# Optimization experiments

Measured on AMD Instinct MI355X. Metric: run time of the kernel, lower is better.

## Reference

```python
import jax, jax.numpy as jnp
from jax import lax


D_MODEL = 2048
BATCH = 4
SEQ = 4096
DEPTH = 4

N_MIXERS = 2
N_POOL_LAYERS = (DEPTH + N_MIXERS - 1) // N_MIXERS
N_LRU_LAYERS = DEPTH // N_MIXERS
POOL_WINDOWS = (2, 4, 8, 16)
POOL_GROUPS = 4
POOL_GROUP_DIM = D_MODEL // POOL_GROUPS
LRU_WIDTH = D_MODEL
LRU_HEADS = 16
LRU_HEAD_DIM = LRU_WIDTH // LRU_HEADS
CONV_WIDTH = 4
LRU_C = 8.0
FFN_DIM = 256 * ((8 * D_MODEL // 3 + 255) // 256)
MEM_LEN = 256
XATTN_HEADS = 4
XATTN_HEAD_DIM = D_MODEL // XATTN_HEADS
MACARON_WEIGHT = 0.5
EPS = 1e-6


def rmsnorm(x, g):
    xf = x.astype(jnp.float32)
    y = xf * lax.rsqrt(jnp.mean(xf * xf, axis=-1, keepdims=True) + EPS)
    return (y * g.astype(jnp.float32)).astype(x.dtype)


def swiglu(u, w_gate, w_up, w_down):
    return (jax.nn.silu(u @ w_gate) * (u @ w_up)) @ w_down


def pool_mixer(u, w_group, scale):
    b, s, d = u.shape
    uf = u.astype(jnp.float32).reshape(b, s, POOL_GROUPS, POOL_GROUP_DIM)
    cs = jnp.concatenate([jnp.zeros((b, 1, POOL_GROUPS, POOL_GROUP_DIM), jnp.float32),
                          jnp.cumsum(uf, axis=1)], axis=1)
    pos = jnp.arange(1, s + 1, dtype=jnp.float32)[None, :, None]
    outs = []
    for g, w in enumerate(POOL_WINDOWS):
        c = cs[:, :, g]
        lower = jnp.concatenate([jnp.zeros((b, w - 1, POOL_GROUP_DIM), jnp.float32),
                                 c[:, :s + 1 - w]], axis=1)
        count = jnp.minimum(pos, float(w))
        outs.append((c[:, 1:] - lower) / count - uf[:, :, g])
    pooled = jnp.stack(outs, axis=2).astype(u.dtype)
    y = jnp.einsum('bsgi,gij->bsgj', pooled, w_group).reshape(b, s, d)
    return y * scale


def rglru_block(u, w_in, conv_w, conv_b, w_a, b_a, w_x, b_x, lam, w_out):
    b, s, _ = u.shape
    proj = u @ w_in
    gate, xr = proj[..., :LRU_WIDTH], proj[..., LRU_WIDTH:]
    xp = jnp.pad(xr, ((0, 0), (CONV_WIDTH - 1, 0), (0, 0)))
    xc = conv_b
    for k in range(CONV_WIDTH):
        xc = xc + xp[:, k:k + s] * conv_w[k]
    xh = xc.reshape(b, s, LRU_HEADS, LRU_HEAD_DIM)
    r = jax.nn.sigmoid((jnp.einsum('bshi,hij->bshj', xh, w_a).reshape(b, s, LRU_WIDTH) + b_a).astype(jnp.float32))
    ig = jax.nn.sigmoid((jnp.einsum('bshi,hij->bshj', xh, w_x).reshape(b, s, LRU_WIDTH) + b_x).astype(jnp.float32))
    log_a = -LRU_C * r * jax.nn.softplus(-lam.astype(jnp.float32))
    a = jnp.exp(log_a)
    bterm = jnp.sqrt(-jnp.expm1(2.0 * log_a)) * ig * xc.astype(jnp.float32)

    def combine(lhs, rhs):
        a1, b1 = lhs
        a2, b2 = rhs
        return a1 * a2, a2 * b1 + b2

    _, h = lax.associative_scan(combine, (a, bterm), axis=1)
    y = h.astype(u.dtype) * jax.nn.gelu(gate)
    return y @ w_out


def mem_cross_attention(u, m, w_q, w_k, w_v, w_o):
    b, s, d = u.shape
    ml = m.shape[1]
    q = (u @ w_q).reshape(b, s, XATTN_HEADS, XATTN_HEAD_DIM)
    k = (m @ w_k).reshape(b, ml, XATTN_HEADS, XATTN_HEAD_DIM)
    v = (m @ w_v).reshape(b, ml, XATTN_HEADS, XATTN_HEAD_DIM)
    scores = jnp.einsum('bshd,bmhd->bhsm', q, k).astype(jnp.float32) * (XATTN_HEAD_DIM ** -0.5)
    p = jax.nn.softmax(scores, axis=-1).astype(v.dtype)
    o = jnp.einsum('bhsm,bmhd->bshd', p, v).reshape(b, s, d)
    return o @ w_o


def setup_inputs(seed: int = 0) -> dict:
    key = jax.random.key(seed)
    ks = jax.random.split(key, 26)
    f32 = jnp.float32

    def nrm(k, shape, fan_in):
        return jax.random.normal(k, shape, f32) * (fan_in ** -0.5)

    def gain(k, shape):
        return 1.0 + 0.02 * jax.random.normal(k, shape, f32)

    a8 = jax.random.uniform(ks[16], (N_LRU_LAYERS, LRU_WIDTH), f32, 0.9, 0.999)
    s_lam = a8 ** (1.0 / LRU_C)
    lru_lambda = jnp.log(s_lam) - jnp.log1p(-s_lam)
    return {
        'x': jax.random.normal(ks[0], (BATCH, SEQ, D_MODEL), f32),
        'mem': jax.random.normal(ks[1], (BATCH, MEM_LEN, D_MODEL), f32),
        'ffn_norm': gain(ks[2], (DEPTH, 2, D_MODEL)),
        'w_ffn_gate': nrm(ks[3], (DEPTH, 2, D_MODEL, FFN_DIM), D_MODEL),
        'w_ffn_up': nrm(ks[4], (DEPTH, 2, D_MODEL, FFN_DIM), D_MODEL),
        'w_ffn_down': nrm(ks[5], (DEPTH, 2, FFN_DIM, D_MODEL), FFN_DIM),
        'mix_norm': gain(ks[6], (DEPTH, D_MODEL)),
        'pool_w': nrm(ks[7], (N_POOL_LAYERS, POOL_GROUPS, POOL_GROUP_DIM, POOL_GROUP_DIM), POOL_GROUP_DIM),
        'pool_scale': gain(ks[8], (N_POOL_LAYERS, D_MODEL)),
        'lru_w_in': nrm(ks[9], (N_LRU_LAYERS, D_MODEL, 2 * LRU_WIDTH), D_MODEL),
        'lru_conv_w': nrm(ks[10], (N_LRU_LAYERS, CONV_WIDTH, LRU_WIDTH), CONV_WIDTH),
        'lru_conv_b': 0.01 * jax.random.normal(ks[11], (N_LRU_LAYERS, LRU_WIDTH), f32),
        'lru_w_a': nrm(ks[12], (N_LRU_LAYERS, LRU_HEADS, LRU_HEAD_DIM, LRU_HEAD_DIM), LRU_HEAD_DIM),
        'lru_b_a': 0.01 * jax.random.normal(ks[13], (N_LRU_LAYERS, LRU_WIDTH), f32),
        'lru_w_x': nrm(ks[14], (N_LRU_LAYERS, LRU_HEADS, LRU_HEAD_DIM, LRU_HEAD_DIM), LRU_HEAD_DIM),
        'lru_b_x': 0.01 * jax.random.normal(ks[15], (N_LRU_LAYERS, LRU_WIDTH), f32),
        'lru_lambda': lru_lambda,
        'lru_w_out': nrm(ks[17], (N_LRU_LAYERS, LRU_WIDTH, D_MODEL), LRU_WIDTH),
        'xattn_norm': gain(ks[18], (DEPTH, D_MODEL)),
        'mem_norm': gain(ks[19], (D_MODEL,)),
        'w_q': nrm(ks[20], (DEPTH, D_MODEL, D_MODEL), D_MODEL),
        'w_k': nrm(ks[21], (DEPTH, D_MODEL, D_MODEL), D_MODEL),
        'w_v': nrm(ks[22], (DEPTH, D_MODEL, D_MODEL), D_MODEL),
        'w_o': nrm(ks[23], (DEPTH, D_MODEL, D_MODEL), D_MODEL),
        'final_norm': gain(ks[24], (D_MODEL,)),
    }


def reference(x, mem, ffn_norm, w_ffn_gate, w_ffn_up, w_ffn_down, mix_norm, pool_w, pool_scale,
              lru_w_in, lru_conv_w, lru_conv_b, lru_w_a, lru_b_a, lru_w_x, lru_b_x, lru_lambda,
              lru_w_out, xattn_norm, mem_norm, w_q, w_k, w_v, w_o, final_norm):
    m = rmsnorm(mem, mem_norm)
    h = x
    for i in range(DEPTH):
        h = h + MACARON_WEIGHT * swiglu(rmsnorm(h, ffn_norm[i, 0]), w_ffn_gate[i, 0], w_ffn_up[i, 0], w_ffn_down[i, 0])
        u = rmsnorm(h, mix_norm[i])
        j = i // N_MIXERS
        if i % N_MIXERS == 0:
            h = h + pool_mixer(u, pool_w[j], pool_scale[j])
        else:
            h = h + rglru_block(u, lru_w_in[j], lru_conv_w[j], lru_conv_b[j], lru_w_a[j], lru_b_a[j],
                                lru_w_x[j], lru_b_x[j], lru_lambda[j], lru_w_out[j])
        h = h + mem_cross_attention(rmsnorm(h, xattn_norm[i]), m, w_q[i], w_k[i], w_v[i], w_o[i])
        h = h + MACARON_WEIGHT * swiglu(rmsnorm(h, ffn_norm[i, 1]), w_ffn_gate[i, 1], w_ffn_up[i, 1], w_ffn_down[i, 1])
    return rmsnorm(h, final_norm)
```

## Files before the change

### kernel.hip

```cpp
#include <hip/hip_runtime.h>
#include <cstdio>
#include <cstdint>

#ifndef MK_SINGLE
#define MK_SINGLE 1
#endif

#define LAS __attribute__((address_space(3)))
#define GAS __attribute__((address_space(1)))
typedef unsigned short bf16_t;
typedef short bf16x8 __attribute__((ext_vector_type(8)));
typedef float f32x4 __attribute__((ext_vector_type(4)));
typedef float f32x2 __attribute__((ext_vector_type(2)));
typedef unsigned u32x4 __attribute__((ext_vector_type(4)));
typedef unsigned u32x2 __attribute__((ext_vector_type(2)));
typedef GAS unsigned gu32;
#define LDS_WAIT() asm volatile("s_waitcnt lgkmcnt(0)" ::: "memory")
#define VM_WAIT() asm volatile("s_waitcnt vmcnt(0)" ::: "memory")

__device__ __forceinline__ unsigned cvt_pk_bf16(float lo, float hi) { unsigned r; asm volatile("v_cvt_pk_bf16_f32 %0, %1, %2" : "=v"(r) : "v"(lo), "v"(hi)); return r; }
__device__ __forceinline__ float wave_sum(float v) {
#pragma unroll
    for (int o = 1; o < 64; o <<= 1) v += __shfl_xor(v, o);
    return v;
}
__device__ __forceinline__ float fast_sigmoid(float x) { return __builtin_amdgcn_rcpf(1.0f + __builtin_amdgcn_exp2f(-1.44269504089f * x)); }

constexpr int BATCH = 4, SEQ = 4096, D = 2048, DEPTH = 4, FF = 5632, MEML = 256, NH = 4, HD = 512, LH = 16;
constexpr int M = BATCH * SEQ;
constexpr int MM = BATCH * MEML;
constexpr float EPS = 1e-6f;

namespace pg8 {
constexpr int BM = 256, BK = 64, HALF = 128, HTB = HALF * BK * 2, STAGE_BYTES = 8 * HTB, NXCD = 8, WGM = 8;
__host__ __device__ __forceinline__ int lds_byte(int r, int c) { const int st = (r >> 4) * 2 + (c >> 5), rr = r & 15, cc = c & 31, ob = rr * 64 + cc * 2; return st * 1024 + (ob ^ (((ob >> 9) & 1) << 5)); }
__host__ __device__ __forceinline__ void stage_rc(int b, int& R, int& C) { const int st = b / 1024, sb = b % 1024, swz = sb ^ (((sb >> 9) & 1) << 5); R = (st >> 1) * 16 + swz / 64; C = (st & 1) * 32 + (swz % 64) / 2; }
__host__ __device__ __forceinline__ int perm32(int rho) { const int n = rho >> 4, i = rho & 15; return 8 * (i >> 2) + 4 * n + (i & 3); }

struct Unit { int pm, pn; const char* a; const char* b; };

template <int MR, int NC, int K_, int LDA, int LDB, int APM, int APN, int ASH, int BPN, int BPM, int BSH>
struct Sched {
    static constexpr int K = K_, lda = LDA, ldb = LDB;
    const char* A; const char* B; int G, c;
    __device__ __forceinline__ bool next(int i, Unit& u) const {
        constexpr int nM = MR / BM, nN = NC / BM, nwg = nM * nN;
        const int L = i * G + c; if (L >= nwg) return false;
        int wgid = L; { constexpr int q = nwg / NXCD, r = nwg % NXCD; const int xcd = wgid % NXCD, off = wgid / NXCD; wgid = (xcd < r ? xcd * (q + 1) : r * (q + 1) + (xcd - r) * q) + off; }
        constexpr int nig = WGM * nN; const int gid = wgid / nig, fm = gid * WGM, gsz = (nM - fm) < WGM ? (nM - fm) : WGM;
        u.pm = fm + ((wgid % nig) % gsz); u.pn = (wgid % nig) / gsz;
        u.a = A + (size_t)u.pm * APM + (size_t)(u.pn >> ASH) * APN; u.b = B + (size_t)u.pn * BPN + (size_t)(u.pm >> BSH) * BPM; return true;
    }
};

__device__ __forceinline__ float row_rstd(const float* part, int row, int fq) {
    const f32x4* p = (const f32x4*)(part + (size_t)row * 32 + fq * 8);
    const f32x4 a = p[0], b = p[1];
    float s = ((a.x + a.y) + (a.z + a.w)) + ((b.x + b.y) + (b.z + b.w));
    s += __shfl_xor(s, 16); s += __shfl_xor(s, 32);
    return rsqrtf(s * (1.0f / 2048.0f) + EPS);
}

struct EpiSwiGLU {
    static constexpr bool PERM = true, AFTER_DRAIN = false;
    bf16_t* O; const float* part;
    __device__ __forceinline__ void operator()(const f32x4 (&acc)[2][2][4][2], const Unit& u, int wr, int wc, int fr, int fq) const {
        const int row0 = u.pm * BM + wr * 64 + fr, col0 = u.pn * HALF + wc * 32 + 8 * fq;
#pragma unroll
        for (int ai = 0; ai < 2; ++ai)
#pragma unroll
            for (int m = 0; m < 4; ++m) { const int row = row0 + ai * HALF + m * 16; const float rs = row_rstd(part, row, fq);
                float o[8];
#pragma unroll
                for (int n = 0; n < 2; ++n)
#pragma unroll
                    for (int j = 0; j < 4; ++j) { const float g = acc[ai][0][m][n][j] * rs, up = acc[ai][1][m][n][j] * rs; o[n * 4 + j] = g * fast_sigmoid(g) * up; }
                u32x4 w; w.x = cvt_pk_bf16(o[0], o[1]); w.y = cvt_pk_bf16(o[2], o[3]); w.z = cvt_pk_bf16(o[4], o[5]); w.w = cvt_pk_bf16(o[6], o[7]);
                *(u32x4*)(O + (size_t)row * FF + col0) = w; }
    }
};
struct EpiResid {
    static constexpr bool PERM = true, AFTER_DRAIN = false;
    float* h; bf16_t* hb; float* part; float alpha;
    __device__ __forceinline__ void operator()(const f32x4 (&acc)[2][2][4][2], const Unit& u, int wr, int wc, int fr, int fq) const {
        const int row0 = u.pm * BM + wr * 64 + fr, col0 = u.pn * BM + wc * 32 + 8 * fq;
#pragma unroll
        for (int ai = 0; ai < 2; ++ai)
#pragma unroll
            for (int m = 0; m < 4; ++m) { const int row = row0 + ai * HALF + m * 16; float* hp = h + (size_t)row * D + col0; bf16_t* bp = hb + (size_t)row * D + col0; float ss = 0.f;
#pragma unroll
                for (int bj = 0; bj < 2; ++bj) { f32x4 x0 = *(const f32x4*)(hp + bj * HALF), x1 = *(const f32x4*)(hp + bj * HALF + 4);
                    x0 = x0 + acc[ai][bj][m][0] * alpha; x1 = x1 + acc[ai][bj][m][1] * alpha;
                    *(f32x4*)(hp + bj * HALF) = x0; *(f32x4*)(hp + bj * HALF + 4) = x1;
                    u32x4 w; w.x = cvt_pk_bf16(x0[0], x0[1]); w.y = cvt_pk_bf16(x0[2], x0[3]); w.z = cvt_pk_bf16(x1[0], x1[1]); w.w = cvt_pk_bf16(x1[2], x1[3]);
                    *(u32x4*)(bp + bj * HALF) = w;
                    ss += ((x0[0] * x0[0] + x0[1] * x0[1]) + (x0[2] * x0[2] + x0[3] * x0[3])) + ((x1[0] * x1[0] + x1[1] * x1[1]) + (x1[2] * x1[2] + x1[3] * x1[3])); }
                ss += __shfl_xor(ss, 16); ss += __shfl_xor(ss, 32);
                if (fq == 0) part[(size_t)row * 32 + u.pn * 4 + wc] = ss;
                if (m & 1) asm volatile("" ::: "memory"); }
    }
};
struct EpiRowScale {
    static constexpr bool PERM = true, AFTER_DRAIN = false;
    bf16_t* O; int ldo; const float* part;
    __device__ __forceinline__ void operator()(const f32x4 (&acc)[2][2][4][2], const Unit& u, int wr, int wc, int fr, int fq) const {
        const int row0 = u.pm * BM + wr * 64 + fr, col0 = u.pn * BM + wc * 32 + 8 * fq;
#pragma unroll
        for (int ai = 0; ai < 2; ++ai)
#pragma unroll
            for (int m = 0; m < 4; ++m) { const int row = row0 + ai * HALF + m * 16; const float rs = row_rstd(part, row, fq); bf16_t* rp = O + (size_t)row * ldo + col0;
#pragma unroll
                for (int bj = 0; bj < 2; ++bj) { const f32x4 v0 = acc[ai][bj][m][0] * rs, v1 = acc[ai][bj][m][1] * rs;
                    u32x4 w; w.x = cvt_pk_bf16(v0[0], v0[1]); w.y = cvt_pk_bf16(v0[2], v0[3]); w.z = cvt_pk_bf16(v1[0], v1[1]); w.w = cvt_pk_bf16(v1[2], v1[3]);
                    *(u32x4*)(rp + bj * HALF) = w; } }
    }
};
struct EpiPlain {
    static constexpr bool PERM = true, AFTER_DRAIN = false;
    bf16_t* O; int ldo;
    __device__ __forceinline__ void operator()(const f32x4 (&acc)[2][2][4][2], const Unit& u, int wr, int wc, int fr, int fq) const {
        const int row0 = u.pm * BM + wr * 64 + fr, col0 = u.pn * BM + wc * 32 + 8 * fq;
#pragma unroll
        for (int ai = 0; ai < 2; ++ai)
#pragma unroll
            for (int m = 0; m < 4; ++m) { bf16_t* rp = O + (size_t)(row0 + ai * HALF + m * 16) * ldo + col0;
#pragma unroll
                for (int bj = 0; bj < 2; ++bj) { const f32x4 v0 = acc[ai][bj][m][0], v1 = acc[ai][bj][m][1];
                    u32x4 w; w.x = cvt_pk_bf16(v0[0], v0[1]); w.y = cvt_pk_bf16(v0[2], v0[3]); w.z = cvt_pk_bf16(v1[0], v1[1]); w.w = cvt_pk_bf16(v1[2], v1[3]);
                    *(u32x4*)(rp + bj * HALF) = w; } }
    }
};
struct EpiLruIn {
    static constexpr bool PERM = true, AFTER_DRAIN = false;
    bf16_t* gg; float* xr; const float* part;
    __device__ __forceinline__ void operator()(const f32x4 (&acc)[2][2][4][2], const Unit& u, int wr, int wc, int fr, int fq) const {
        const int row0 = u.pm * BM + wr * 64 + fr; const bool isg = u.pn < 8; const int col0 = (isg ? u.pn : u.pn - 8) * BM + wc * 32 + 8 * fq;
#pragma unroll
        for (int ai = 0; ai < 2; ++ai)
#pragma unroll
            for (int m = 0; m < 4; ++m) { const int row = row0 + ai * HALF + m * 16; const float rs = row_rstd(part, row, fq);
#pragma unroll
                for (int bj = 0; bj < 2; ++bj) { const f32x4 v0 = acc[ai][bj][m][0] * rs, v1 = acc[ai][bj][m][1] * rs;
                    if (isg) { float o[8];
#pragma unroll
                        for (int j = 0; j < 8; ++j) { const float x = j < 4 ? v0[j] : v1[j - 4]; o[j] = x * fast_sigmoid(1.5957691216f * (x + 0.044715f * x * x * x)); }
                        u32x4 w; w.x = cvt_pk_bf16(o[0], o[1]); w.y = cvt_pk_bf16(o[2], o[3]); w.z = cvt_pk_bf16(o[4], o[5]); w.w = cvt_pk_bf16(o[6], o[7]);
                        *(u32x4*)(gg + (size_t)row * D + col0 + bj * HALF) = w; }
                    else { float* xp = xr + (size_t)row * D + col0 + bj * HALF; *(f32x4*)xp = v0; *(f32x4*)(xp + 4) = v1; } } }
    }
};
struct EpiGates {
    static constexpr bool PERM = true, AFTER_DRAIN = false;
    float* A; float* Bt; const float* xc; const float* ba; const float* bx; const float* sp8;
    __device__ __forceinline__ void operator()(const f32x4 (&acc)[2][2][4][2], const Unit& u, int wr, int wc, int fr, int fq) const {
        const int row0 = u.pm * BM + wr * 64 + fr, c0 = u.pn * HALF + wc * 32 + 8 * fq;
        f32x4 bav[2], bxv[2], spv[2];
#pragma unroll
        for (int n = 0; n < 2; ++n) { bav[n] = *(const f32x4*)(ba + c0 + 4 * n); bxv[n] = *(const f32x4*)(bx + c0 + 4 * n); spv[n] = *(const f32x4*)(sp8 + c0 + 4 * n); }
#pragma unroll
        for (int ai = 0; ai < 2; ++ai)
#pragma unroll
            for (int m = 0; m < 4; ++m) { const int row = row0 + ai * HALF + m * 16; const float* xp = xc + (size_t)row * D + c0;
#pragma unroll
                for (int n = 0; n < 2; ++n) { const f32x4 xv = *(const f32x4*)(xp + 4 * n); f32x4 av, bv;
#pragma unroll
                    for (int j = 0; j < 4; ++j) { const float r = fast_sigmoid(acc[ai][0][m][n][j] + bav[n][j]), ig = fast_sigmoid(acc[ai][1][m][n][j] + bxv[n][j]);
                        const float la = -r * spv[n][j], t = 2.0f * la;
                        const float a = __builtin_amdgcn_exp2f(1.44269504089f * la);
                        const float ser = -t * (1.0f + 0.5f * t * (1.0f + (1.0f / 3.0f) * t * (1.0f + 0.25f * t * (1.0f + 0.2f * t * (1.0f + (1.0f / 6.0f) * t)))));
                        const float om = t > -0.3f ? ser : 1.0f - __builtin_amdgcn_exp2f(1.44269504089f * t);
                        av[j] = a; bv[j] = sqrtf(om) * ig * xv[j]; }
                    *(f32x4*)(A + (size_t)row * D + c0 + 4 * n) = av; *(f32x4*)(Bt + (size_t)row * D + c0 + 4 * n) = bv; }
                if (m & 1) asm volatile("" ::: "memory"); }
    }
};
struct EpiSoftmax {
    static constexpr bool PERM = true, AFTER_DRAIN = true;
    bf16_t* P;
    __device__ __forceinline__ void fused(f32x4 (&acc)[2][2][4][2], const Unit& u, int wr, int wc, int fr, int fq, LAS unsigned char* lds, int wid, int lane) const {
        LAS float* X = (LAS float*)lds; LAS float* Y = (LAS float*)(lds + 4096);
#pragma unroll
        for (int ai = 0; ai < 2; ++ai)
#pragma unroll
            for (int m = 0; m < 4; ++m) { float mx = -3.0e38f;
#pragma unroll
                for (int bj = 0; bj < 2; ++bj)
#pragma unroll
                    for (int n = 0; n < 2; ++n) { const f32x4 x = acc[ai][bj][m][n]; mx = fmaxf(mx, fmaxf(fmaxf(x[0], x[1]), fmaxf(x[2], x[3]))); }
                mx = fmaxf(mx, __shfl_xor(mx, 16)); mx = fmaxf(mx, __shfl_xor(mx, 32));
                if (fq == 0) X[(ai * HALF + wr * 64 + m * 16 + fr) * 4 + wc] = mx; }
        LDS_WAIT(); __builtin_amdgcn_s_barrier(); asm volatile("" ::: "memory");
#pragma unroll
        for (int ai = 0; ai < 2; ++ai)
#pragma unroll
            for (int m = 0; m < 4; ++m) { const int r = ai * HALF + wr * 64 + m * 16 + fr; const f32x4 v = *(const LAS f32x4*)(X + r * 4);
                const float mx = fmaxf(fmaxf(v[0], v[1]), fmaxf(v[2], v[3])) * 1.44269504089f; float s = 0.f;
#pragma unroll
                for (int bj = 0; bj < 2; ++bj)
#pragma unroll
                    for (int n = 0; n < 2; ++n)
#pragma unroll
                        for (int j = 0; j < 4; ++j) { const float p = __builtin_amdgcn_exp2f(acc[ai][bj][m][n][j] * 1.44269504089f - mx); acc[ai][bj][m][n][j] = p; s += p; }
                s += __shfl_xor(s, 16); s += __shfl_xor(s, 32);
                if (fq == 0) Y[r * 4 + wc] = s; }
        LDS_WAIT(); __builtin_amdgcn_s_barrier(); asm volatile("" ::: "memory");
#pragma unroll
        for (int ai = 0; ai < 2; ++ai)
#pragma unroll
            for (int m = 0; m < 4; ++m) { const int r = ai * HALF + wr * 64 + m * 16 + fr; const f32x4 v = *(const LAS f32x4*)(Y + r * 4);
                const float inv = 1.0f / ((v[0] + v[1]) + (v[2] + v[3])); bf16_t* rp = P + (size_t)(u.pm * BM + r) * 1024 + u.pn * BM + wc * 32 + 8 * fq;
#pragma unroll
                for (int bj = 0; bj < 2; ++bj) { const f32x4 v0 = acc[ai][bj][m][0] * inv, v1 = acc[ai][bj][m][1] * inv;
                    u32x4 w; w.x = cvt_pk_bf16(v0[0], v0[1]); w.y = cvt_pk_bf16(v0[2], v0[3]); w.z = cvt_pk_bf16(v1[0], v1[1]); w.w = cvt_pk_bf16(v1[2], v1[3]);
                    *(u32x4*)(rp + bj * HALF) = w; } }
    }
};

template <class Epi, bool ALIGN_EPI, class SchedT>
__device__ __forceinline__ void gemm_phase(LAS unsigned char* lds, const SchedT& S, const Epi& E) {
    int tid_ = threadIdx.x; asm volatile("" : "+v"(tid_));
    const int tid = tid_, wid = __builtin_amdgcn_readfirstlane(tid >> 6), lane = tid & 63, wr = wid >> 2, wc = wid & 3, fr = lane & 15, fq = lane >> 4;
    constexpr int K = SchedT::K, nt = K / BK;
    static_assert(K % 128 == 0 && K >= 256, "K multiple of 128, >= 256");
    unsigned voffA[2], voffB[2];
#pragma unroll
    for (int i = 0; i < 2; ++i) { int R, C; stage_rc(tid * 16 + i * 8192, R, C); const int Rb = Epi::PERM ? ((R & ~31) + perm32(R & 31)) : R;
        voffA[i] = (unsigned)(R * SchedT::lda + C) * 2u; voffB[i] = (unsigned)(Rb * SchedT::ldb + C) * 2u; }
    constexpr size_t kstep = (size_t)(BK * 2);
    constexpr size_t hstepA = (size_t)HALF * SchedT::lda * 2, hstepB = (size_t)HALF * SchedT::ldb * 2;
    const unsigned ldsw = (unsigned)wid * 1024u;
    const int aoff = lds_byte(wr * 64 + fr, fq * 8), boff = lds_byte(wc * 32 + fr, fq * 8);
#define PG8_SA(b, h) (((b) * 2 + (h)) * HTB)
#define PG8_SB(b, h) ((4 + (b) * 2 + (h)) * HTB)
#define PG8_STAGE(bufoff, gbase, voff) do { _Pragma("unroll") for (int _i = 0; _i < 2; ++_i) \
        __builtin_amdgcn_global_load_lds((const unsigned*)((const char*)(gbase) + (voff)[_i]), (LAS unsigned*)(lds + (bufoff) + ldsw + _i * 8192), 16, 0, 0); } while (0)
#define PG8_LDA(dst, b, h) do { _Pragma("unroll") for (int m = 0; m < 4; ++m) _Pragma("unroll") for (int k = 0; k < 2; ++k) dst[m][k] = *(const LAS bf16x8*)(lds + PG8_SA(b, h) + aoff + m * 2048 + k * 1024); } while (0)
#define PG8_LDB(dst, b, h) do { _Pragma("unroll") for (int n = 0; n < 2; ++n) _Pragma("unroll") for (int k = 0; k < 2; ++k) dst[n][k] = *(const LAS bf16x8*)(lds + PG8_SB(b, h) + boff + n * 2048 + k * 1024); } while (0)
#define PG8_MMA(ai, bj, At, Bt) do { __builtin_amdgcn_s_setprio(1); _Pragma("unroll") for (int m = 0; m < 4; ++m) _Pragma("unroll") for (int n = 0; n < 2; ++n) _Pragma("unroll") for (int k = 0; k < 2; ++k) \
        acc[ai][bj][m][n] = __builtin_amdgcn_mfma_f32_16x16x32_bf16(Bt[n][k], At[m][k], acc[ai][bj][m][n], 0, 0, 0); __builtin_amdgcn_s_setprio(0); } while (0)
#define PG8_WAIT_V(n) asm volatile("s_waitcnt vmcnt(" #n ")" ::: "memory")
#define PG8_WAIT_L(n) asm volatile("s_waitcnt lgkmcnt(" #n ")" ::: "memory")
#define PG8_BAR __builtin_amdgcn_s_barrier()
#define PG8_SCHED __builtin_amdgcn_sched_barrier(0)
    Unit cur, nxt; int ui = 0;
    if (!S.next(0, cur)) return;
    f32x4 acc[2][2][4][2];
#pragma unroll
    for (int a = 0; a < 2; ++a)
#pragma unroll
        for (int b = 0; b < 2; ++b)
#pragma unroll
            for (int m = 0; m < 4; ++m)
#pragma unroll
                for (int n = 0; n < 2; ++n) acc[a][b][m][n] = (f32x4){0.f, 0.f, 0.f, 0.f};
    bf16x8 At[4][2], B0[2][2], B1[2][2];
    const char* cA = cur.a; const char* cB = cur.b;
    PG8_STAGE(PG8_SB(0, 0), cB, voffB); PG8_STAGE(PG8_SB(0, 1), cB + hstepB, voffB); PG8_STAGE(PG8_SA(0, 0), cA, voffA); PG8_STAGE(PG8_SA(0, 1), cA + hstepA, voffA);
    if (wr == 1) PG8_BAR;
    PG8_WAIT_V(2); PG8_BAR;
    PG8_STAGE(PG8_SB(1, 0), cB + kstep, voffB); PG8_STAGE(PG8_SA(1, 0), cA + kstep, voffA); PG8_STAGE(PG8_SB(1, 1), cB + hstepB + kstep, voffB);
    PG8_WAIT_V(6); PG8_BAR;
    for (;;) {
        const bool has_next = S.next(ui + 1, nxt);
        const char* nA = has_next ? nxt.a : cA; const char* nB = has_next ? nxt.b : cB;
#pragma unroll 1
        for (int t = 0; t < nt; t += 2) {
            const bool last = (t == nt - 2);
            const char* a1 = cA + (size_t)(t + 1) * kstep;
            const char* a2 = last ? nA : cA + (size_t)(t + 2) * kstep; const char* b2 = last ? nB : cB + (size_t)(t + 2) * kstep;
            const char* a3 = a2 + kstep; const char* b3 = b2 + kstep;
            PG8_LDB(B0, 0, 0); PG8_LDB(B1, 0, 1); PG8_SCHED; PG8_LDA(At, 0, 0); PG8_STAGE(PG8_SA(1, 1), a1 + hstepA, voffA);
            PG8_WAIT_V(8); PG8_WAIT_L(0); PG8_BAR; PG8_MMA(0, 0, At, B0); PG8_MMA(0, 1, At, B1); PG8_BAR; PG8_SCHED;
            PG8_LDA(At, 0, 1); PG8_STAGE(PG8_SB(0, 0), b2, voffB); PG8_STAGE(PG8_SB(0, 1), b2 + hstepB, voffB); PG8_STAGE(PG8_SA(0, 0), a2, voffA);
            PG8_WAIT_V(8); PG8_WAIT_L(0); PG8_BAR; PG8_MMA(1, 0, At, B0); PG8_MMA(1, 1, At, B1); PG8_BAR; PG8_SCHED;
            PG8_LDB(B0, 1, 0); PG8_LDB(B1, 1, 1); PG8_SCHED; PG8_LDA(At, 1, 0); PG8_STAGE(PG8_SA(0, 1), a2 + hstepA, voffA);
            PG8_WAIT_V(8); PG8_WAIT_L(0); PG8_BAR; PG8_MMA(0, 0, At, B0); PG8_MMA(0, 1, At, B1); PG8_BAR; PG8_SCHED;
            PG8_LDA(At, 1, 1); PG8_STAGE(PG8_SB(1, 0), b3, voffB); PG8_STAGE(PG8_SB(1, 1), b3 + hstepB, voffB); PG8_STAGE(PG8_SA(1, 0), a3, voffA);
            PG8_WAIT_V(8); PG8_WAIT_L(0); PG8_BAR; PG8_MMA(1, 0, At, B0); PG8_MMA(1, 1, At, B1); PG8_BAR; PG8_SCHED;
        }
        if constexpr (ALIGN_EPI) { if (wr == 0) PG8_BAR; }
        if constexpr (!Epi::AFTER_DRAIN) { E(acc, cur, wr, wc, fr, fq); }
        if (!has_next) break;
#pragma unroll
        for (int a = 0; a < 2; ++a)
#pragma unroll
            for (int b = 0; b < 2; ++b)
#pragma unroll
                for (int m = 0; m < 4; ++m)
#pragma unroll
                    for (int n = 0; n < 2; ++n) acc[a][b][m][n] = (f32x4){0.f, 0.f, 0.f, 0.f};
        cur = nxt; cA = nA; cB = nB; ++ui;
        if constexpr (ALIGN_EPI) { if (wr == 1) PG8_BAR; }
    }
    PG8_WAIT_V(0);
    if constexpr (!ALIGN_EPI) { if (wr == 0) PG8_BAR; }
    PG8_BAR;
    if constexpr (Epi::AFTER_DRAIN) { E.fused(acc, cur, wr, wc, fr, fq, lds, wid, lane); }
#undef PG8_SA
#undef PG8_SB
#undef PG8_STAGE
#undef PG8_LDA
#undef PG8_LDB
#undef PG8_MMA
#undef PG8_WAIT_V
#undef PG8_WAIT_L
#undef PG8_BAR
#undef PG8_SCHED
}
}

constexpr size_t MiB = 1u << 20;
constexpr size_t WS_CTL = 0, CTL_ZERO_BYTES = 1 * MiB;
constexpr size_t WS_SP = 1 * MiB;
constexpr size_t WS_CHA = 2 * MiB, WS_CHB = 4 * MiB;
constexpr size_t WS_PART = 6 * MiB;
constexpr size_t WS_MB = 8 * MiB;
constexpr size_t WS_KALL = 12 * MiB;
constexpr size_t WS_VTALL = 28 * MiB;
constexpr size_t WS_WGU = 48 * MiB;
constexpr size_t WS_WD = 400 * MiB;
constexpr size_t WS_WQ = 576 * MiB, WS_WK = 608 * MiB, WS_WV = 640 * MiB, WS_WO = 672 * MiB;
constexpr size_t WS_WIN = 704 * MiB;
constexpr size_t WS_WOUT = 736 * MiB;
constexpr size_t WS_WP = 752 * MiB;
constexpr size_t WS_WGATE = 756 * MiB;
constexpr size_t WS_HB = 760 * MiB;
constexpr size_t WS_ACT = 824 * MiB;
constexpr size_t WS_S = 1000 * MiB;
constexpr size_t WS_Q = WS_S, WS_P = WS_S + 64 * MiB, WS_O = WS_S + 96 * MiB;
constexpr size_t WS_POOLED = WS_S;
constexpr size_t WS_GG = WS_S, WS_XC32 = WS_S + 64 * MiB, WS_BT = WS_S + 192 * MiB, WS_XCB = WS_S + 320 * MiB;
constexpr size_t WS_XR = WS_ACT;
constexpr size_t WS_END = WS_S + 384 * MiB;
constexpr int CW_BAR = 4096;
constexpr int LDS_BYTES = 147456, MISC_OFF = LDS_BYTES - 512;

#define XB_TMO      128
#define XB_XCNT(j)  (256  + 64 * (j))
#define XB_XSUB(j)  (1280 + 64 * (j))
#define XB_XGEN(j)  (2304 + 64 * (j))
#define XB_TOP      3328
#define XB_TOPGEN   3392
#define XCD_BAR_WORDS 3456
#define XB_SPIN_CAP (1u << 18)
__device__ __forceinline__ unsigned xb_ld(unsigned* p)              { return __hip_atomic_load(p, __ATOMIC_RELAXED, __HIP_MEMORY_SCOPE_AGENT); }
__device__ __forceinline__ unsigned xb_add(unsigned* p, unsigned v) { return __hip_atomic_fetch_add(p, v, __ATOMIC_RELAXED, __HIP_MEMORY_SCOPE_AGENT); }
__device__ __forceinline__ unsigned xb_xcc_id() { return (unsigned)__builtin_amdgcn_s_getreg((3 << 11) | 20) & 0xFu; }
#define XB_SPIN(cond, bar) do { unsigned _sp = 0; while (cond) { __builtin_amdgcn_s_sleep(1); \
    if ((++_sp & 255u) == 0u) { if (xb_ld(&(bar)[XB_TMO])) break; if (_sp > XB_SPIN_CAP) { atomicAdd(&(bar)[XB_TMO], 1u); break; } } } } while (0)
struct XcdBarrier { unsigned* bar; unsigned x; volatile LAS unsigned* st; };
__device__ __forceinline__ XcdBarrier xcd_barrier_post(unsigned* bar, volatile LAS unsigned* st) {
    XcdBarrier b; b.bar = bar; b.x = xb_xcc_id(); b.st = st;
    if (threadIdx.x == 0) (void)xb_add(&bar[XB_XCNT(b.x)], 1u);
    return b;
}
__device__ __forceinline__ void xcd_barrier_complete(unsigned* bar, unsigned x, unsigned& nloc, unsigned& nx) {
    const unsigned G = gridDim.x * gridDim.y * gridDim.z;
    unsigned sum, cnt, mine, sp = 0u;
    for (;;) {
        sum = 0u; cnt = 0u; mine = 0u;
#pragma unroll
        for (unsigned j = 0; j < 16; ++j) { const unsigned c = xb_ld(&bar[XB_XCNT(j)]); sum += c; cnt += (c > 0u) ? 1u : 0u; mine = (j == x) ? c : mine; }
        if (sum == G) break;
        __builtin_amdgcn_s_sleep(1);
        if ((++sp & 255u) == 0u) { if (xb_ld(&bar[XB_TMO])) break; if (sp > XB_SPIN_CAP) { atomicAdd(&bar[XB_TMO], 1u); break; } }
    }
    nloc = mine > 0u ? mine : 1u; nx = cnt > 0u ? cnt : 1u;
}
__device__ __forceinline__ void xcd_barrier(const XcdBarrier& b) {
    asm volatile("s_waitcnt vmcnt(0)" ::: "memory");
    __syncthreads();
    if (threadIdx.x == 0) {
        unsigned* bar = b.bar;
        __builtin_amdgcn_s_waitcnt(0);
        unsigned nloc = b.st[0], nx = b.st[1];
        if (nloc == 0u) { xcd_barrier_complete(bar, b.x, nloc, nx); b.st[0] = nloc; b.st[1] = nx; }
        const unsigned old = xb_add(&bar[XB_XSUB(b.x)], 1u);
        const unsigned gen = old / nloc;
        if (old + 1u == (gen + 1u) * nloc) {
            __builtin_amdgcn_fence(__ATOMIC_RELEASE, "agent");
            asm volatile("s_waitcnt vmcnt(0)" ::: "memory");
            const unsigned og = xb_add(&bar[XB_TOP], 1u);
            const unsigned tg = og / nx;
            if (og + 1u == (tg + 1u) * nx) xb_add(&bar[XB_TOPGEN], 1u);
            else XB_SPIN(xb_ld(&bar[XB_TOPGEN]) == tg, bar);
            __builtin_amdgcn_fence(__ATOMIC_ACQUIRE, "agent");
            xb_add(&bar[XB_XGEN(b.x)], 1u);
            asm volatile("s_waitcnt vmcnt(0)" ::: "memory");
        } else {
            XB_SPIN(xb_ld(&bar[XB_XGEN(b.x)]) == gen, bar);
            __builtin_amdgcn_fence(__ATOMIC_ACQUIRE, "agent");
            asm volatile("s_waitcnt vmcnt(0)" ::: "memory");
        }
    }
    __syncthreads();
}

__device__ __forceinline__ void tr_item(const float* src, int ldw, bf16_t* dst, int ldd, const float* ks, const float* ns, float sc, bf16_t* dstz, LAS float* scr, int lane) {
    f32x4 v[16];
    const float* s0 = src + (size_t)(lane >> 4) * ldw + (lane & 15) * 4;
#pragma unroll
    for (int i = 0; i < 16; ++i) v[i] = *(const f32x4*)(s0 + (size_t)(4 * i) * ldw);
#pragma unroll
    for (int i = 0; i < 16; ++i) { LAS float* p = scr + ((lane >> 4) + 4 * i) * 65 + (lane & 15) * 4; p[0] = v[i][0]; p[1] = v[i][1]; p[2] = v[i][2]; p[3] = v[i][3]; }
    LDS_WAIT(); asm volatile("" ::: "memory");
    const int c = lane & 7;
    f32x4 k0v = (f32x4){sc, sc, sc, sc}, k1v = k0v;
    if (ks) { k0v = *(const f32x4*)(ks + 8 * c) * sc; k1v = *(const f32x4*)(ks + 8 * c + 4) * sc; }
#pragma unroll
    for (int j = 0; j < 8; ++j) { const int n = (lane >> 3) + 8 * j; const LAS float* s = scr + (8 * c) * 65 + n; const float nsv = ns ? ns[n] : 1.0f;
        u32x4 o; o.x = cvt_pk_bf16(s[0 * 65] * k0v[0] * nsv, s[1 * 65] * k0v[1] * nsv); o.y = cvt_pk_bf16(s[2 * 65] * k0v[2] * nsv, s[3 * 65] * k0v[3] * nsv);
        o.z = cvt_pk_bf16(s[4 * 65] * k1v[0] * nsv, s[5 * 65] * k1v[1] * nsv); o.w = cvt_pk_bf16(s[6 * 65] * k1v[2] * nsv, s[7 * 65] * k1v[3] * nsv);
        *(u32x4*)(dst + (size_t)n * ldd + 8 * c) = o;
        if (dstz) *(u32x4*)(dstz + (size_t)n * ldd + 8 * c) = (u32x4){0u, 0u, 0u, 0u}; }
    LDS_WAIT(); asm volatile("" ::: "memory");
}

struct Args { const float* in[25]; float* out; unsigned char* ws; int step, phase; };

__device__ __forceinline__ void prologue(const Args& args, LAS unsigned char* lds, int lane, int wave, int bx, int G) {
    unsigned char* ws = args.ws;
    LAS float* scr = (LAS float*)(lds + wave * 16640);
    const int gw = bx * 8 + wave, NGW = G * 8;
    constexpr int I_GU = 32 * 88, N_GU = 16 * I_GU, I_D = 88 * 32, N_D = 8 * I_D, I_SQ = 32 * 32, N_SQ = 16 * I_SQ, I_IN = 32 * 64, N_IN = 2 * I_IN, I_OUT = 32 * 32, N_OUT = 2 * I_OUT,
                  I_P = 8 * 8, N_P = 8 * I_P, I_G = 4, N_G = 64 * I_G, NITEMS = N_GU + N_D + N_SQ + N_IN + N_OUT + N_P + N_G;
    for (int it = gw; it < NITEMS; it += NGW) {
        int r = it; const float* src; int ldw; bf16_t* dst; int ldd; const float* ks = nullptr; const float* ns = nullptr; float sc = 1.0f; bf16_t* dstz = nullptr;
        if (r < N_GU) { const int mat = r / I_GU, item = r % I_GU, lw = mat >> 1, up = mat & 1, k0 = (item / 88) * 64, n0 = (item % 88) * 64;
            src = (up ? args.in[4] : args.in[3]) + (size_t)lw * D * FF + (size_t)k0 * FF + n0; ldw = FF;
            dst = (bf16_t*)(ws + WS_WGU) + (size_t)lw * (2 * FF) * D + (size_t)(256 * (n0 >> 7) + (n0 & 127) + up * 128) * D + k0; ldd = D; ks = args.in[2] + lw * D + k0; }
        else if ((r -= N_GU) < N_D) { const int lw = r / I_D, item = r % I_D, k0 = (item / 32) * 64, n0 = (item % 32) * 64;
            src = args.in[5] + (size_t)lw * FF * D + (size_t)k0 * D + n0; ldw = D; dst = (bf16_t*)(ws + WS_WD) + (size_t)lw * D * FF + (size_t)n0 * FF + k0; ldd = FF; }
        else if ((r -= N_D) < N_SQ) { const int mat = r / I_SQ, item = r % I_SQ, which = mat >> 2, L = mat & 3, k0 = (item / 32) * 64, n0 = (item % 32) * 64;
            src = (which == 0 ? args.in[20] : which == 1 ? args.in[21] : which == 2 ? args.in[22] : args.in[23]) + (size_t)L * D * D + (size_t)k0 * D + n0; ldw = D;
            dst = (bf16_t*)(ws + (which == 0 ? WS_WQ : which == 1 ? WS_WK : which == 2 ? WS_WV : WS_WO)) + (size_t)L * D * D + (size_t)n0 * D + k0; ldd = D;
            if (which == 0) { ks = args.in[18] + L * D + k0; sc = 0.04419417382415922f; } }
        else if ((r -= N_SQ) < N_IN) { const int j = r / I_IN, item = r % I_IN, k0 = (item / 64) * 64, n0 = (item % 64) * 64;
            src = args.in[9] + (size_t)j * D * 4096 + (size_t)k0 * 4096 + n0; ldw = 4096; dst = (bf16_t*)(ws + WS_WIN) + (size_t)j * 4096 * D + (size_t)n0 * D + k0; ldd = D; ks = args.in[6] + (2 * j + 1) * D + k0; }
        else if ((r -= N_IN) < N_OUT) { const int j = r / I_OUT, item = r % I_OUT, k0 = (item / 32) * 64, n0 = (item % 32) * 64;
            src = args.in[17] + (size_t)j * D * D + (size_t)k0 * D + n0; ldw = D; dst = (bf16_t*)(ws + WS_WOUT) + (size_t)j * D * D + (size_t)n0 * D + k0; ldd = D; }
        else if ((r -= N_OUT) < N_P) { const int mat = r / I_P, item = r % I_P, j = mat >> 2, g = mat & 3, k0 = (item / 8) * 64, n0 = (item % 8) * 64;
            src = args.in[7] + (size_t)mat * 512 * 512 + (size_t)k0 * 512 + n0; ldw = 512; dst = (bf16_t*)(ws + WS_WP) + (size_t)j * D * 512 + (size_t)(g * 512 + n0) * 512 + k0; ldd = 512;
            ks = args.in[6] + (2 * j) * D + g * 512 + k0; ns = args.in[8] + j * D + g * 512 + n0; }
        else { r -= N_P; const int mat = r / I_G, item = r % I_G, j = mat >> 5, isx = (mat >> 4) & 1, hh = mat & 15, k0 = (item >> 1) * 64, n0 = (item & 1) * 64;
            src = (isx ? args.in[14] : args.in[12]) + (size_t)(j * 16 + hh) * 128 * 128 + (size_t)k0 * 128 + n0; ldw = 128;
            bf16_t* rowp = (bf16_t*)(ws + WS_WGATE) + (size_t)j * 4096 * 256 + (size_t)(hh * 256 + isx * 128 + n0) * 256;
            dst = rowp + (hh & 1) * 128 + k0; dstz = rowp + ((hh & 1) ^ 1) * 128 + k0; ldd = 256; }
        tr_item(src, ldw, dst, ldd, ks, ns, sc, dstz, scr, lane);
    }
    { const float* x = args.in[0]; float* h = args.out; bf16_t* hb = (bf16_t*)(ws + WS_HB); float* part = (float*)(ws + WS_PART);
      for (int row = gw; row < M; row += NGW) { const f32x4* xr = (const f32x4*)(x + (size_t)row * D) + lane; f32x4 v[8]; float ss = 0.f;
#pragma unroll
          for (int j = 0; j < 8; ++j) { v[j] = xr[64 * j]; ss += (v[j][0] * v[j][0] + v[j][1] * v[j][1]) + (v[j][2] * v[j][2] + v[j][3] * v[j][3]); }
          ss = wave_sum(ss);
          f32x4* hr = (f32x4*)(h + (size_t)row * D) + lane; u32x2* br = (u32x2*)(hb + (size_t)row * D) + lane;
#pragma unroll
          for (int j = 0; j < 8; ++j) { hr[64 * j] = v[j]; u32x2 w; w.x = cvt_pk_bf16(v[j][0], v[j][1]); w.y = cvt_pk_bf16(v[j][2], v[j][3]); br[64 * j] = w; }
          if (lane < 32) part[(size_t)row * 32 + lane] = lane == 0 ? ss : 0.f; } }
    { const float* mem = args.in[1]; const float* g = args.in[19]; bf16_t* mb = (bf16_t*)(ws + WS_MB);
      for (int row = gw; row < MM; row += NGW) { const f32x4* xr = (const f32x4*)(mem + (size_t)row * D) + lane; f32x4 v[8]; float ss = 0.f;
#pragma unroll
          for (int j = 0; j < 8; ++j) { v[j] = xr[64 * j]; ss += (v[j][0] * v[j][0] + v[j][1] * v[j][1]) + (v[j][2] * v[j][2] + v[j][3] * v[j][3]); }
          const float rs = rsqrtf(wave_sum(ss) * (1.0f / 2048.0f) + EPS); u32x2* br = (u32x2*)(mb + (size_t)row * D) + lane;
#pragma unroll
          for (int j = 0; j < 8; ++j) { const f32x4 gv = *((const f32x4*)g + lane + 64 * j); const f32x4 o = v[j] * rs * gv; u32x2 w; w.x = cvt_pk_bf16(o[0], o[1]); w.y = cvt_pk_bf16(o[2], o[3]); br[64 * j] = w; } } }
    { const float* lam = args.in[16]; float* sp = (float*)(ws + WS_SP);
      for (int i = gw * 64 + lane; i < 2 * D; i += NGW * 64) { const float z = -lam[i]; sp[i] = 8.0f * (fmaxf(z, 0.f) + log1pf(expf(-fabsf(z)))); } }
}

constexpr int PD = 256 * D * 2;
typedef pg8::Sched<M,      2 * FF,  D,   D,    D,      PD,            0,       0,   PD,             0,                0> ShGU;
typedef pg8::Sched<M,      D,       FF,  FF,   FF,     256 * FF * 2,  0,       0,   256 * FF * 2,   0,                0> ShDown;
typedef pg8::Sched<M,      D,       512, D,    512,    PD,            512 * 2, 1,   256 * 512 * 2,  0,                0> ShPool;
typedef pg8::Sched<M,      2 * D,   D,   D,    D,      PD,            0,       0,   PD,             0,                0> ShLruIn;
typedef pg8::Sched<M,      2 * D,   256, D,    256,    PD,            256 * 2, 1,   256 * 256 * 2,  0,                0> ShGates;
typedef pg8::Sched<M,      D,       D,   D,    D,      PD,            0,       0,   PD,             0,                0> ShDD;
typedef pg8::Sched<M,      NH*MEML, HD,  D,    4 * D,  PD,            HD * 2,  0,   HD * 2,         256 * 4 * D * 2,  4> ShScore;
typedef pg8::Sched<M,      D,       256, 1024, MM,     256 * 1024 * 2, 256 * 2, 1,  256 * MM * 2,   256 * 2,          4> ShPV;
typedef pg8::Sched<MM,     4 * D,   D,   D,    D,      PD,            0,       0,   PD,             0,                0> ShK;
typedef pg8::Sched<4 * D,  MM,      D,   D,    D,      PD,            0,       0,   PD,             0,                0> ShV;

#define PHASE_VARS() int tid = threadIdx.x; asm volatile("" : "+v"(tid)); unsigned char* ws = args.ws; asm volatile("" : "+s"(ws)); float* h = args.out; asm volatile("" : "+s"(h)); \
    bf16_t* hb = (bf16_t*)(ws + WS_HB); float* part = (float*)(ws + WS_PART); (void)tid; (void)h; (void)hb; (void)part
__global__ void __launch_bounds__(512, 2) mk_fwd(Args args) {
    extern __shared__ __attribute__((aligned(16))) unsigned char lds_raw[];
    LAS unsigned char* lds = (LAS unsigned char*)lds_raw;
    const int G = gridDim.x, bx = blockIdx.x;
#if MK_SINGLE
    volatile LAS unsigned* MISC = (volatile LAS unsigned*)(lds + MISC_OFF);
    if (threadIdx.x < 32) MISC[threadIdx.x] = 0u;
    __syncthreads();
    XcdBarrier bar = xcd_barrier_post((unsigned*)(args.ws + WS_CTL) + CW_BAR, MISC + 8);
#define GRID_BAR() xcd_barrier(bar)
#define PH(k) true
    const int s_lo = 0, s_hi = 8; const bool do_pro = true, do_fin = true;
#else
#define GRID_BAR() do {} while (0)
#define PH(k) (args.phase == (k))
    const int s_lo = args.step, s_hi = (args.step >= 0 && args.step < 8) ? args.step + 1 : args.step; const bool do_pro = args.step == -1, do_fin = args.step == 8;
#endif

    if (do_pro) {
        if (PH(0)) { PHASE_VARS(); prologue(args, lds, tid & 63, __builtin_amdgcn_readfirstlane(tid >> 6), bx, G); GRID_BAR(); }
        if (PH(1)) {
            PHASE_VARS(); const int G2 = G / 2;
            if (bx < G2) { ShK S{(const char*)(ws + WS_MB), (const char*)(ws + WS_WK), G2, bx}; pg8::EpiPlain E{(bf16_t*)(ws + WS_KALL), 4 * D}; pg8::gemm_phase<pg8::EpiPlain, true>(lds, S, E); }
            else { ShV S{(const char*)(ws + WS_WV), (const char*)(ws + WS_MB), G - G2, bx - G2}; pg8::EpiPlain E{(bf16_t*)(ws + WS_VTALL), MM}; pg8::gemm_phase<pg8::EpiPlain, true>(lds, S, E); }
        }
    }
#pragma unroll 1
    for (int s = s_lo; s < s_hi; ++s) {
        const int L = s >> 1, lw = s;
        if (PH(0)) { PHASE_VARS(); ShGU S{(const char*)hb, (const char*)(ws + WS_WGU) + (size_t)lw * (2 * FF) * D * 2, G, bx};
            pg8::EpiSwiGLU E{(bf16_t*)(ws + WS_ACT), part};
            pg8::gemm_phase<pg8::EpiSwiGLU, true>(lds, S, E); GRID_BAR(); }
        if (PH(1)) { PHASE_VARS(); ShDown S{(const char*)(ws + WS_ACT), (const char*)(ws + WS_WD) + (size_t)lw * D * FF * 2, G, bx};
            pg8::EpiResid E{h, hb, part, 0.5f};
            pg8::gemm_phase<pg8::EpiResid, true>(lds, S, E); GRID_BAR(); }
        if ((s & 1) == 0) {
            const int j = L >> 1;
            if ((L & 1) == 0) {
                if (PH(2)) { PHASE_VARS(); bf16_t* pooled = (bf16_t*)(ws + WS_POOLED); LAS float* R = (LAS float*)lds;
                    for (int blk = bx; blk < M / 64; blk += G) { const int t0 = blk * 64, seq0 = (t0 / SEQ) * SEQ;
                        if (tid < 79) { const int row = t0 - 15 + tid; float rs = 0.f;
                            if (row >= seq0) { const f32x4* p = (const f32x4*)(part + (size_t)row * 32); float sacc = 0.f;
#pragma unroll
                                for (int q = 0; q < 8; ++q) { const f32x4 a = p[q]; sacc += (a[0] + a[1]) + (a[2] + a[3]); }
                                rs = rsqrtf(sacc * (1.0f / 2048.0f) + EPS); }
                            R[tid] = rs; }
                        __syncthreads();
                        const int w = 2 << (tid >> 7); const float* hc = h + 4 * tid; f32x4 S4 = (f32x4){0.f, 0.f, 0.f, 0.f};
                        for (int r = t0 - (w - 1); r < t0; ++r) if (r >= seq0) S4 = S4 + *(const f32x4*)(hc + (size_t)r * D) * R[r - t0 + 15];
#pragma unroll 4
                        for (int t = t0; t < t0 + 64; ++t) { const f32x4 uv = *(const f32x4*)(hc + (size_t)t * D) * R[t - t0 + 15]; S4 = S4 + uv; const int tt = t - seq0;
                            if (t > t0 && tt >= w) S4 = S4 - *(const f32x4*)(hc + (size_t)(t - w) * D) * R[t - w - t0 + 15];
                            const float ic = 1.0f / (float)(tt + 1 < w ? tt + 1 : w); const f32x4 o = S4 * ic - uv;
                            u32x2 pk; pk.x = cvt_pk_bf16(o[0], o[1]); pk.y = cvt_pk_bf16(o[2], o[3]); *(u32x2*)(pooled + (size_t)t * D + 4 * tid) = pk; }
                        __syncthreads(); }
                    GRID_BAR(); }
                if (PH(3)) { PHASE_VARS(); ShPool S{(const char*)(ws + WS_POOLED), (const char*)(ws + WS_WP) + (size_t)j * D * 512 * 2, G, bx};
                    pg8::EpiResid E{h, hb, part, 1.0f};
                    pg8::gemm_phase<pg8::EpiResid, true>(lds, S, E); GRID_BAR(); }
            } else {
                if (PH(2)) { PHASE_VARS(); ShLruIn S{(const char*)hb, (const char*)(ws + WS_WIN) + (size_t)j * 4096 * D * 2, G, bx};
                    pg8::EpiLruIn E{(bf16_t*)(ws + WS_GG), (float*)(ws + WS_XR), part};
                    pg8::gemm_phase<pg8::EpiLruIn, true>(lds, S, E); GRID_BAR(); }
                if (PH(3)) { PHASE_VARS(); const float* xr = (const float*)(ws + WS_XR); float* xc32 = (float*)(ws + WS_XC32); bf16_t* xcb = (bf16_t*)(ws + WS_XCB);
                    const float* cw = args.in[10] + (size_t)j * 4 * D + 4 * tid; const f32x4 w0 = *(const f32x4*)cw, w1 = *(const f32x4*)(cw + D), w2 = *(const f32x4*)(cw + 2 * D), w3 = *(const f32x4*)(cw + 3 * D);
                    const f32x4 cb = *(const f32x4*)(args.in[11] + (size_t)j * D + 4 * tid);
                    for (int blk = bx; blk < M / 64; blk += G) { const int t0 = blk * 64, seq0 = (t0 / SEQ) * SEQ; const float* xp = xr + 4 * tid; const f32x4 z = (f32x4){0.f, 0.f, 0.f, 0.f};
                        f32x4 x0 = t0 > seq0 ? *(const f32x4*)(xp + (size_t)(t0 - 3) * D) : z, x1 = t0 > seq0 ? *(const f32x4*)(xp + (size_t)(t0 - 2) * D) : z, x2 = t0 > seq0 ? *(const f32x4*)(xp + (size_t)(t0 - 1) * D) : z;
#pragma unroll 8
                        for (int t = t0; t < t0 + 64; ++t) { const f32x4 x3 = *(const f32x4*)(xp + (size_t)t * D); const f32x4 o = cb + x0 * w0 + x1 * w1 + x2 * w2 + x3 * w3;
                            *(f32x4*)(xc32 + (size_t)t * D + 4 * tid) = o; u32x2 pk; pk.x = cvt_pk_bf16(o[0], o[1]); pk.y = cvt_pk_bf16(o[2], o[3]); *(u32x2*)(xcb + (size_t)t * D + 4 * tid) = pk;
                            x0 = x1; x1 = x2; x2 = x3; } }
                    GRID_BAR(); }
                if (PH(4)) { PHASE_VARS(); ShGates S{(const char*)(ws + WS_XCB), (const char*)(ws + WS_WGATE) + (size_t)j * 4096 * 256 * 2, G, bx};
                    pg8::EpiGates E{(float*)(ws + WS_XR), (float*)(ws + WS_BT), (const float*)(ws + WS_XC32), args.in[13] + (size_t)j * D, args.in[15] + (size_t)j * D, (const float*)(ws + WS_SP) + (size_t)j * D};
                    pg8::gemm_phase<pg8::EpiGates, true>(lds, S, E); GRID_BAR(); }
                if (PH(5)) { PHASE_VARS(); const float* av = (const float*)(ws + WS_XR); const float* bv = (const float*)(ws + WS_BT); float* chA = (float*)(ws + WS_CHA); float* chB = (float*)(ws + WS_CHB);
                    for (int blk = bx; blk < M / 64; blk += G) { const int t0 = blk * 64; f32x4 Ap = (f32x4){1.f, 1.f, 1.f, 1.f}, Hs = (f32x4){0.f, 0.f, 0.f, 0.f};
#pragma unroll 8
                        for (int t = t0; t < t0 + 64; ++t) { const f32x4 a4 = *(const f32x4*)(av + (size_t)t * D + 4 * tid), b4 = *(const f32x4*)(bv + (size_t)t * D + 4 * tid); Hs = a4 * Hs + b4; Ap = Ap * a4; }
                        *(f32x4*)(chA + (size_t)blk * D + 4 * tid) = Ap; *(f32x4*)(chB + (size_t)blk * D + 4 * tid) = Hs; }
                    GRID_BAR(); }
                if (PH(6)) { PHASE_VARS(); const float* av = (const float*)(ws + WS_XR); const float* bv = (const float*)(ws + WS_BT); const float* chA = (const float*)(ws + WS_CHA); const float* chB = (const float*)(ws + WS_CHB);
                    const bf16_t* gg = (const bf16_t*)(ws + WS_GG); bf16_t* yb = (bf16_t*)(ws + WS_XCB);
                    for (int blk = bx; blk < M / 64; blk += G) { const int t0 = blk * 64, c0 = (blk / 64) * 64; f32x4 Hs = (f32x4){0.f, 0.f, 0.f, 0.f};
                        for (int c = c0; c < blk; ++c) { const f32x4 a4 = *(const f32x4*)(chA + (size_t)c * D + 4 * tid), b4 = *(const f32x4*)(chB + (size_t)c * D + 4 * tid); Hs = a4 * Hs + b4; }
#pragma unroll 8
                        for (int t = t0; t < t0 + 64; ++t) { const f32x4 a4 = *(const f32x4*)(av + (size_t)t * D + 4 * tid), b4 = *(const f32x4*)(bv + (size_t)t * D + 4 * tid); Hs = a4 * Hs + b4;
                            const u32x2 gk = *(const u32x2*)(gg + (size_t)t * D + 4 * tid);
                            const float g0 = __uint_as_float(gk.x << 16), g1 = __uint_as_float(gk.x & 0xffff0000u), g2 = __uint_as_float(gk.y << 16), g3 = __uint_as_float(gk.y & 0xffff0000u);
                            u32x2 pk; pk.x = cvt_pk_bf16(Hs[0] * g0, Hs[1] * g1); pk.y = cvt_pk_bf16(Hs[2] * g2, Hs[3] * g3); *(u32x2*)(yb + (size_t)t * D + 4 * tid) = pk; } }
                    GRID_BAR(); }
                if (PH(7)) { PHASE_VARS(); ShDD S{(const char*)(ws + WS_XCB), (const char*)(ws + WS_WOUT) + (size_t)j * D * D * 2, G, bx};
                    pg8::EpiResid E{h, hb, part, 1.0f};
                    pg8::gemm_phase<pg8::EpiResid, true>(lds, S, E); GRID_BAR(); }
            }
            if (PH(8)) { PHASE_VARS(); ShDD S{(const char*)hb, (const char*)(ws + WS_WQ) + (size_t)L * D * D * 2, G, bx};
                pg8::EpiRowScale E{(bf16_t*)(ws + WS_Q), D, part};
                pg8::gemm_phase<pg8::EpiRowScale, true>(lds, S, E); GRID_BAR(); }
            if (PH(9)) { PHASE_VARS(); ShScore S{(const char*)(ws + WS_Q), (const char*)(ws + WS_KALL) + (size_t)L * D * 2, G, bx};
                pg8::EpiSoftmax E{(bf16_t*)(ws + WS_P)};
                pg8::gemm_phase<pg8::EpiSoftmax, false>(lds, S, E); GRID_BAR(); }
            if (PH(10)) { PHASE_VARS(); ShPV S{(const char*)(ws + WS_P), (const char*)(ws + WS_VTALL) + (size_t)L * D * MM * 2, G, bx};
                pg8::EpiPlain E{(bf16_t*)(ws + WS_O), D};
                pg8::gemm_phase<pg8::EpiPlain, true>(lds, S, E); GRID_BAR(); }
            if (PH(11)) { PHASE_VARS(); ShDD S{(const char*)(ws + WS_O), (const char*)(ws + WS_WO) + (size_t)L * D * D * 2, G, bx};
                pg8::EpiResid E{h, hb, part, 1.0f};
                pg8::gemm_phase<pg8::EpiResid, true>(lds, S, E); GRID_BAR(); }
        }
    }
    if (do_fin) { PHASE_VARS(); const float* g = args.in[24]; const int lane = tid & 63, gw = bx * 8 + (tid >> 6), NGW = G * 8;
        for (int row = gw; row < M; row += NGW) { f32x4* xr = (f32x4*)(h + (size_t)row * D) + lane; f32x4 v[8]; float ss = 0.f;
#pragma unroll
            for (int jj = 0; jj < 8; ++jj) { v[jj] = xr[64 * jj]; ss += (v[jj][0] * v[jj][0] + v[jj][1] * v[jj][1]) + (v[jj][2] * v[jj][2] + v[jj][3] * v[jj][3]); }
            const float rs = rsqrtf(wave_sum(ss) * (1.0f / 2048.0f) + EPS);
#pragma unroll
            for (int jj = 0; jj < 8; ++jj) { const f32x4 gv = *((const f32x4*)g + lane + 64 * jj); xr[64 * jj] = v[jj] * rs * gv; } } }
}

extern "C" void kernel_launch(void* const* d_in, const int* in_sizes, int n_in, void* d_out, int out_size, void* d_ws, size_t ws_size, hipStream_t stream) {
    static int grid = 0;
    if (grid == 0) {
        if (n_in != 25 || in_sizes[0] != M * D || out_size != M * D || ws_size < WS_END) { fprintf(stderr, "kernel_launch: unexpected shapes (n_in %d, in0 %d, out %d, ws %zu, need %zu); nothing launched\n", n_in, n_in > 0 ? in_sizes[0] : -1, out_size, ws_size, (size_t)WS_END); grid = -1; return; }
        int dev = 0, cus = 0, per_cu = 0;
        if (hipGetDevice(&dev) != hipSuccess || hipDeviceGetAttribute(&cus, hipDeviceAttributeMultiprocessorCount, dev) != hipSuccess) { fprintf(stderr, "kernel_launch: device query failed\n"); grid = -1; return; }
        if (hipFuncSetAttribute((const void*)mk_fwd, hipFuncAttributeMaxDynamicSharedMemorySize, LDS_BYTES) != hipSuccess) { fprintf(stderr, "kernel_launch: hipFuncSetAttribute failed\n"); grid = -1; return; }
        if (hipOccupancyMaxActiveBlocksPerMultiprocessor(&per_cu, (const void*)mk_fwd, 512, LDS_BYTES) != hipSuccess || per_cu < 1) fprintf(stderr, "kernel_launch: occupancy query says %d\n", per_cu);
        (void)hipGetLastError();
        grid = cus;
        if (grid != 256) { fprintf(stderr, "kernel_launch: built for 256 CUs, found %d; nothing launched\n", cus); grid = -1; return; }
    }
    if (grid < 0) return;
    Args a{};
    for (int i = 0; i < 25; ++i) a.in[i] = (const float*)d_in[i];
    a.out = (float*)d_out; a.ws = (unsigned char*)d_ws;
#if MK_SINGLE
    if (hipMemsetAsync((char*)d_ws + WS_CTL, 0, CTL_ZERO_BYTES, stream) != hipSuccess) { fprintf(stderr, "kernel_launch: memset failed\n"); return; }
    a.step = 0; a.phase = 0;
    hipLaunchKernelGGL(mk_fwd, dim3(grid), dim3(512), LDS_BYTES, stream, a);
#else
    auto launch = [&](int s, int p) { a.step = s; a.phase = p; hipLaunchKernelGGL(mk_fwd, dim3(grid), dim3(512), LDS_BYTES, stream, a); };
    launch(-1, 0); launch(-1, 1);
    for (int s = 0; s < 8; ++s) { launch(s, 0); launch(s, 1);
        if ((s & 1) == 0) { const int L = s >> 1;
            if ((L & 1) == 0) { launch(s, 2); launch(s, 3); } else { for (int p = 2; p <= 7; ++p) launch(s, p); }
            for (int p = 8; p <= 11; ++p) launch(s, p); } }
    launch(8, 0);
#endif
    const hipError_t le = hipPeekAtLastError();
    if (le != hipSuccess) fprintf(stderr, "kernel_launch: launch failed: %s\n", hipGetErrorName(le));
}
```

Baseline: 11.93 ms.

## Fold Wq into memory keys and Wo into values for cross-attention

Cross-attention no longer runs a separate Q projection and output projection per layer. Per layer, batch and head it precomputes K·Wq (with the gain and softmax scale baked into a pre-scaled Wq) and V·Wo. Scores then come straight from the normalized hidden state through one K=2048 GEMM, with the row rstd applied in the softmax epilogue, and the output comes from one P·(VWo) GEMM that feeds the residual. This removes two large D×D GEMMs per layer in exchange for small memory-side precomputes. The fp32 copy of the conv output is also dropped, so the gates epilogue reads the bf16 copy, trading a little precision for less memory traffic. Repetition macros for profiling are added but default to one pass.

```diff
diff --git a/kernel.hip b/kernel.hip
--- a/kernel.hip
+++ b/kernel.hip
@@ -6,6 +6,21 @@
 #define MK_SINGLE 1
 #endif
 
+#ifndef REP_PRO
+#define REP_PRO 1
+#endif
+#ifndef REP_GU
+#define REP_GU 1
+#endif
+#ifndef REP_DOWN
+#define REP_DOWN 1
+#endif
+#ifndef REP_THIN
+#define REP_THIN 1
+#endif
+#ifndef REP_RES2K
+#define REP_RES2K 1
+#endif
 #define LAS __attribute__((address_space(3)))
 #define GAS __attribute__((address_space(1)))
 typedef unsigned short bf16_t;
@@ -39,17 +54,38 @@
 
 struct Unit { int pm, pn; const char* a; const char* b; };
 
+template <int nM, int nN> __device__ __forceinline__ bool unit_order(int i, int G, int c, int& pm, int& pn) {
+    constexpr int nwg = nM * nN;
+    const int L = i * G + c; if (L >= nwg) return false;
+    int wgid = L; { constexpr int q = nwg / NXCD, r = nwg % NXCD; const int xcd = wgid % NXCD, off = wgid / NXCD; wgid = (xcd < r ? xcd * (q + 1) : r * (q + 1) + (xcd - r) * q) + off; }
+    constexpr int nig = WGM * nN; const int gid = wgid / nig, fm = gid * WGM, gsz = (nM - fm) < WGM ? (nM - fm) : WGM;
+    pm = fm + ((wgid % nig) % gsz); pn = (wgid % nig) / gsz; return true;
+}
 template <int MR, int NC, int K_, int LDA, int LDB, int APM, int APN, int ASH, int BPN, int BPM, int BSH>
 struct Sched {
     static constexpr int K = K_, lda = LDA, ldb = LDB;
     const char* A; const char* B; int G, c;
     __device__ __forceinline__ bool next(int i, Unit& u) const {
-        constexpr int nM = MR / BM, nN = NC / BM, nwg = nM * nN;
-        const int L = i * G + c; if (L >= nwg) return false;
-        int wgid = L; { constexpr int q = nwg / NXCD, r = nwg % NXCD; const int xcd = wgid % NXCD, off = wgid / NXCD; wgid = (xcd < r ? xcd * (q + 1) : r * (q + 1) + (xcd - r) * q) + off; }
-        constexpr int nig = WGM * nN; const int gid = wgid / nig, fm = gid * WGM, gsz = (nM - fm) < WGM ? (nM - fm) : WGM;
-        u.pm = fm + ((wgid % nig) % gsz); u.pn = (wgid % nig) / gsz;
+        if (!unit_order<MR / BM, NC / BM>(i, G, c, u.pm, u.pn)) return false;
         u.a = A + (size_t)u.pm * APM + (size_t)(u.pn >> ASH) * APN; u.b = B + (size_t)u.pn * BPN + (size_t)(u.pm >> BSH) * BPM; return true;
+    }
+};
+struct SchedG {
+    static constexpr int K = 512, lda = 16384, ldb = 2048;
+    const char* KV; const char* WQN; int G, c;
+    __device__ __forceinline__ bool next(int i, Unit& u) const {
+        if (!unit_order<64, 8>(i, G, c, u.pm, u.pn)) return false;
+        const int L = u.pm >> 4, b = (u.pm >> 2) & 3, h = u.pm & 3;
+        u.a = KV + ((size_t)(b * 256) * 16384 + L * 2048 + h * 512) * 2; u.b = WQN + ((size_t)L * 2048 * 2048 + (size_t)u.pn * 256 * 2048 + h * 512) * 2; return true;
+    }
+};
+struct SchedH {
+    static constexpr int K = 512, lda = 2048, ldb = 16384;
+    const char* WOT; const char* KV; int G, c;
+    __device__ __forceinline__ bool next(int i, Unit& u) const {
+        if (!unit_order<32, 16>(i, G, c, u.pm, u.pn)) return false;
+        const int L = u.pm >> 3, b = u.pn >> 2, h = u.pn & 3;
+        u.a = WOT + ((size_t)u.pm * 256 * 2048 + h * 512) * 2; u.b = KV + ((size_t)(b * 256) * 16384 + 8192 + L * 2048 + h * 512) * 2; return true;
     }
 };
 
@@ -97,7 +133,7 @@
                     ss += ((x0[0] * x0[0] + x0[1] * x0[1]) + (x0[2] * x0[2] + x0[3] * x0[3])) + ((x1[0] * x1[0] + x1[1] * x1[1]) + (x1[2] * x1[2] + x1[3] * x1[3])); }
                 ss += __shfl_xor(ss, 16); ss += __shfl_xor(ss, 32);
                 if (fq == 0) part[(size_t)row * 32 + u.pn * 4 + wc] = ss;
-                if (m & 1) asm volatile("" ::: "memory"); }
+                if (m == 3) asm volatile("" ::: "memory"); }
     }
 };
 struct EpiRowScale {
@@ -151,7 +187,7 @@
 };
 struct EpiGates {
     static constexpr bool PERM = true, AFTER_DRAIN = false;
-    float* A; float* Bt; const float* xc; const float* ba; const float* bx; const float* sp8;
+    float* A; float* Bt; const bf16_t* xc; const float* ba; const float* bx; const float* sp8;
     __device__ __forceinline__ void operator()(const f32x4 (&acc)[2][2][4][2], const Unit& u, int wr, int wc, int fr, int fq) const {
         const int row0 = u.pm * BM + wr * 64 + fr, c0 = u.pn * HALF + wc * 32 + 8 * fq;
         f32x4 bav[2], bxv[2], spv[2];
@@ -160,9 +196,10 @@
 #pragma unroll
         for (int ai = 0; ai < 2; ++ai)
 #pragma unroll
-            for (int m = 0; m < 4; ++m) { const int row = row0 + ai * HALF + m * 16; const float* xp = xc + (size_t)row * D + c0;
-#pragma unroll
-                for (int n = 0; n < 2; ++n) { const f32x4 xv = *(const f32x4*)(xp + 4 * n); f32x4 av, bv;
+            for (int m = 0; m < 4; ++m) { const int row = row0 + ai * HALF + m * 16; const u32x4 xk = *(const u32x4*)(xc + (size_t)row * D + c0);
+#pragma unroll
+                for (int n = 0; n < 2; ++n) { const unsigned k0 = n == 0 ? xk.x : xk.z, k1 = n == 0 ? xk.y : xk.w;
+                    const f32x4 xv = (f32x4){__uint_as_float(k0 << 16), __uint_as_float(k0 & 0xffff0000u), __uint_as_float(k1 << 16), __uint_as_float(k1 & 0xffff0000u)}; f32x4 av, bv;
 #pragma unroll
                     for (int j = 0; j < 4; ++j) { const float r = fast_sigmoid(acc[ai][0][m][n][j] + bav[n][j]), ig = fast_sigmoid(acc[ai][1][m][n][j] + bxv[n][j]);
                         const float la = -r * spv[n][j], t = 2.0f * la;
@@ -176,17 +213,17 @@
 };
 struct EpiSoftmax {
     static constexpr bool PERM = true, AFTER_DRAIN = true;
-    bf16_t* P;
+    bf16_t* P; const float* part;
     __device__ __forceinline__ void fused(f32x4 (&acc)[2][2][4][2], const Unit& u, int wr, int wc, int fr, int fq, LAS unsigned char* lds, int wid, int lane) const {
         LAS float* X = (LAS float*)lds; LAS float* Y = (LAS float*)(lds + 4096);
 #pragma unroll
         for (int ai = 0; ai < 2; ++ai)
 #pragma unroll
-            for (int m = 0; m < 4; ++m) { float mx = -3.0e38f;
+            for (int m = 0; m < 4; ++m) { float mx = -3.0e38f; const float rs = row_rstd(part, u.pm * BM + ai * HALF + wr * 64 + m * 16 + fr, fq);
 #pragma unroll
                 for (int bj = 0; bj < 2; ++bj)
 #pragma unroll
-                    for (int n = 0; n < 2; ++n) { const f32x4 x = acc[ai][bj][m][n]; mx = fmaxf(mx, fmaxf(fmaxf(x[0], x[1]), fmaxf(x[2], x[3]))); }
+                    for (int n = 0; n < 2; ++n) { acc[ai][bj][m][n] = acc[ai][bj][m][n] * rs; const f32x4 x = acc[ai][bj][m][n]; mx = fmaxf(mx, fmaxf(fmaxf(x[0], x[1]), fmaxf(x[2], x[3]))); }
                 mx = fmaxf(mx, __shfl_xor(mx, 16)); mx = fmaxf(mx, __shfl_xor(mx, 32));
                 if (fq == 0) X[(ai * HALF + wr * 64 + m * 16 + fr) * 4 + wc] = mx; }
         LDS_WAIT(); __builtin_amdgcn_s_barrier(); asm volatile("" ::: "memory");
@@ -315,11 +352,11 @@
 constexpr size_t WS_CHA = 2 * MiB, WS_CHB = 4 * MiB;
 constexpr size_t WS_PART = 6 * MiB;
 constexpr size_t WS_MB = 8 * MiB;
-constexpr size_t WS_KALL = 12 * MiB;
-constexpr size_t WS_VTALL = 28 * MiB;
+constexpr size_t WS_KV = 12 * MiB;
 constexpr size_t WS_WGU = 48 * MiB;
 constexpr size_t WS_WD = 400 * MiB;
-constexpr size_t WS_WQ = 576 * MiB, WS_WK = 608 * MiB, WS_WV = 640 * MiB, WS_WO = 672 * MiB;
+constexpr size_t WS_WQN = 576 * MiB;
+constexpr size_t WS_WK = 608 * MiB, WS_WV = 640 * MiB, WS_WO = 672 * MiB;
 constexpr size_t WS_WIN = 704 * MiB;
 constexpr size_t WS_WOUT = 736 * MiB;
 constexpr size_t WS_WP = 752 * MiB;
@@ -327,10 +364,12 @@
 constexpr size_t WS_HB = 760 * MiB;
 constexpr size_t WS_ACT = 824 * MiB;
 constexpr size_t WS_S = 1000 * MiB;
-constexpr size_t WS_Q = WS_S, WS_P = WS_S + 64 * MiB, WS_O = WS_S + 96 * MiB;
+constexpr size_t WS_P = WS_S;
 constexpr size_t WS_POOLED = WS_S;
-constexpr size_t WS_GG = WS_S, WS_XC32 = WS_S + 64 * MiB, WS_BT = WS_S + 192 * MiB, WS_XCB = WS_S + 320 * MiB;
+constexpr size_t WS_GG = WS_S, WS_BT = WS_S + 64 * MiB, WS_XCB = WS_S + 192 * MiB;
 constexpr size_t WS_XR = WS_ACT;
+constexpr size_t WS_GALL = WS_S + 256 * MiB;
+constexpr size_t WS_HALL = WS_S + 320 * MiB;
 constexpr size_t WS_END = WS_S + 384 * MiB;
 constexpr int CW_BAR = 4096;
 constexpr int LDS_BYTES = 147456, MISC_OFF = LDS_BYTES - 512;
@@ -416,38 +455,49 @@
     LDS_WAIT(); asm volatile("" ::: "memory");
 }
 
+template <class T> __device__ __forceinline__ T* uniform_ptr(T* p) {
+    const unsigned long long v = (unsigned long long)p; const unsigned lo = __builtin_amdgcn_readfirstlane((unsigned)v), hi = __builtin_amdgcn_readfirstlane((unsigned)(v >> 32));
+    return (T*)(((unsigned long long)hi << 32) | lo);
+}
 struct Args { const float* in[25]; float* out; unsigned char* ws; int step, phase; };
 
 __device__ __forceinline__ void prologue(const Args& args, LAS unsigned char* lds, int lane, int wave, int bx, int G) {
     unsigned char* ws = args.ws;
     LAS float* scr = (LAS float*)(lds + wave * 16640);
     const int gw = bx * 8 + wave, NGW = G * 8;
-    constexpr int I_GU = 32 * 88, N_GU = 16 * I_GU, I_D = 88 * 32, N_D = 8 * I_D, I_SQ = 32 * 32, N_SQ = 16 * I_SQ, I_IN = 32 * 64, N_IN = 2 * I_IN, I_OUT = 32 * 32, N_OUT = 2 * I_OUT,
+    constexpr int I_GU = 32 * 88, N_GU = 16 * I_GU, I_D = 88 * 32, N_D = 8 * I_D, I_SQ = 32 * 32, N_SQ = 12 * I_SQ, I_IN = 32 * 64, N_IN = 2 * I_IN, I_OUT = 32 * 32, N_OUT = 2 * I_OUT,
                   I_P = 8 * 8, N_P = 8 * I_P, I_G = 4, N_G = 64 * I_G, NITEMS = N_GU + N_D + N_SQ + N_IN + N_OUT + N_P + N_G;
     for (int it = gw; it < NITEMS; it += NGW) {
-        int r = it; const float* src; int ldw; bf16_t* dst; int ldd; const float* ks = nullptr; const float* ns = nullptr; float sc = 1.0f; bf16_t* dstz = nullptr;
+        int r = it;
         if (r < N_GU) { const int mat = r / I_GU, item = r % I_GU, lw = mat >> 1, up = mat & 1, k0 = (item / 88) * 64, n0 = (item % 88) * 64;
-            src = (up ? args.in[4] : args.in[3]) + (size_t)lw * D * FF + (size_t)k0 * FF + n0; ldw = FF;
-            dst = (bf16_t*)(ws + WS_WGU) + (size_t)lw * (2 * FF) * D + (size_t)(256 * (n0 >> 7) + (n0 & 127) + up * 128) * D + k0; ldd = D; ks = args.in[2] + lw * D + k0; }
-        else if ((r -= N_GU) < N_D) { const int lw = r / I_D, item = r % I_D, k0 = (item / 32) * 64, n0 = (item % 32) * 64;
-            src = args.in[5] + (size_t)lw * FF * D + (size_t)k0 * D + n0; ldw = D; dst = (bf16_t*)(ws + WS_WD) + (size_t)lw * D * FF + (size_t)n0 * FF + k0; ldd = FF; }
-        else if ((r -= N_D) < N_SQ) { const int mat = r / I_SQ, item = r % I_SQ, which = mat >> 2, L = mat & 3, k0 = (item / 32) * 64, n0 = (item % 32) * 64;
-            src = (which == 0 ? args.in[20] : which == 1 ? args.in[21] : which == 2 ? args.in[22] : args.in[23]) + (size_t)L * D * D + (size_t)k0 * D + n0; ldw = D;
-            dst = (bf16_t*)(ws + (which == 0 ? WS_WQ : which == 1 ? WS_WK : which == 2 ? WS_WV : WS_WO)) + (size_t)L * D * D + (size_t)n0 * D + k0; ldd = D;
-            if (which == 0) { ks = args.in[18] + L * D + k0; sc = 0.04419417382415922f; } }
-        else if ((r -= N_SQ) < N_IN) { const int j = r / I_IN, item = r % I_IN, k0 = (item / 64) * 64, n0 = (item % 64) * 64;
-            src = args.in[9] + (size_t)j * D * 4096 + (size_t)k0 * 4096 + n0; ldw = 4096; dst = (bf16_t*)(ws + WS_WIN) + (size_t)j * 4096 * D + (size_t)n0 * D + k0; ldd = D; ks = args.in[6] + (2 * j + 1) * D + k0; }
-        else if ((r -= N_IN) < N_OUT) { const int j = r / I_OUT, item = r % I_OUT, k0 = (item / 32) * 64, n0 = (item % 32) * 64;
-            src = args.in[17] + (size_t)j * D * D + (size_t)k0 * D + n0; ldw = D; dst = (bf16_t*)(ws + WS_WOUT) + (size_t)j * D * D + (size_t)n0 * D + k0; ldd = D; }
-        else if ((r -= N_OUT) < N_P) { const int mat = r / I_P, item = r % I_P, j = mat >> 2, g = mat & 3, k0 = (item / 8) * 64, n0 = (item % 8) * 64;
-            src = args.in[7] + (size_t)mat * 512 * 512 + (size_t)k0 * 512 + n0; ldw = 512; dst = (bf16_t*)(ws + WS_WP) + (size_t)j * D * 512 + (size_t)(g * 512 + n0) * 512 + k0; ldd = 512;
-            ks = args.in[6] + (2 * j) * D + g * 512 + k0; ns = args.in[8] + j * D + g * 512 + n0; }
-        else { r -= N_P; const int mat = r / I_G, item = r % I_G, j = mat >> 5, isx = (mat >> 4) & 1, hh = mat & 15, k0 = (item >> 1) * 64, n0 = (item & 1) * 64;
-            src = (isx ? args.in[14] : args.in[12]) + (size_t)(j * 16 + hh) * 128 * 128 + (size_t)k0 * 128 + n0; ldw = 128;
+            tr_item((up ? args.in[4] : args.in[3]) + (size_t)lw * D * FF + (size_t)k0 * FF + n0, FF,
+                    (bf16_t*)(ws + WS_WGU) + (size_t)lw * (2 * FF) * D + (size_t)(256 * (n0 >> 7) + (n0 & 127) + up * 128) * D + k0, D, args.in[2] + lw * D + k0, nullptr, 1.0f, nullptr, scr, lane); continue; }
+        r -= N_GU;
+        if (r < N_D) { const int lw = r / I_D, item = r % I_D, k0 = (item / 32) * 64, n0 = (item % 32) * 64;
+            tr_item(args.in[5] + (size_t)lw * FF * D + (size_t)k0 * D + n0, D, (bf16_t*)(ws + WS_WD) + (size_t)lw * D * FF + (size_t)n0 * FF + k0, FF, nullptr, nullptr, 1.0f, nullptr, scr, lane); continue; }
+        r -= N_D;
+        if (r < N_SQ) { const int mat = r / I_SQ, item = r % I_SQ, which = mat >> 2, L = mat & 3, k0 = (item / 32) * 64, n0 = (item % 32) * 64;
+            tr_item((which == 0 ? args.in[21] : which == 1 ? args.in[22] : args.in[23]) + (size_t)L * D * D + (size_t)k0 * D + n0, D,
+                    (bf16_t*)(ws + WS_WK + (size_t)which * 32 * MiB) + (size_t)L * D * D + (size_t)n0 * D + k0, D, nullptr, nullptr, 1.0f, nullptr, scr, lane); continue; }
+        r -= N_SQ;
+        if (r < N_IN) { const int j = r / I_IN, item = r % I_IN, k0 = (item / 64) * 64, n0 = (item % 64) * 64;
+            tr_item(args.in[9] + (size_t)j * D * 4096 + (size_t)k0 * 4096 + n0, 4096, (bf16_t*)(ws + WS_WIN) + (size_t)j * 4096 * D + (size_t)n0 * D + k0, D, args.in[6] + (2 * j + 1) * D + k0, nullptr, 1.0f, nullptr, scr, lane); continue; }
+        r -= N_IN;
+        if (r < N_OUT) { const int j = r / I_OUT, item = r % I_OUT, k0 = (item / 32) * 64, n0 = (item % 32) * 64;
+            tr_item(args.in[17] + (size_t)j * D * D + (size_t)k0 * D + n0, D, (bf16_t*)(ws + WS_WOUT) + (size_t)j * D * D + (size_t)n0 * D + k0, D, nullptr, nullptr, 1.0f, nullptr, scr, lane); continue; }
+        r -= N_OUT;
+        if (r < N_P) { const int mat = r / I_P, item = r % I_P, j = mat >> 2, g = mat & 3, k0 = (item / 8) * 64, n0 = (item % 8) * 64;
+            tr_item(args.in[7] + (size_t)mat * 512 * 512 + (size_t)k0 * 512 + n0, 512, (bf16_t*)(ws + WS_WP) + (size_t)j * D * 512 + (size_t)(g * 512 + n0) * 512 + k0, 512,
+                    args.in[6] + (2 * j) * D + g * 512 + k0, args.in[8] + j * D + g * 512 + n0, 1.0f, nullptr, scr, lane); continue; }
+        r -= N_P;
+        { const int mat = r / I_G, item = r % I_G, j = mat >> 5, isx = (mat >> 4) & 1, hh = mat & 15, k0 = (item >> 1) * 64, n0 = (item & 1) * 64;
             bf16_t* rowp = (bf16_t*)(ws + WS_WGATE) + (size_t)j * 4096 * 256 + (size_t)(hh * 256 + isx * 128 + n0) * 256;
-            dst = rowp + (hh & 1) * 128 + k0; dstz = rowp + ((hh & 1) ^ 1) * 128 + k0; ldd = 256; }
-        tr_item(src, ldw, dst, ldd, ks, ns, sc, dstz, scr, lane);
-    }
+            tr_item((isx ? args.in[14] : args.in[12]) + (size_t)(j * 16 + hh) * 128 * 128 + (size_t)k0 * 128 + n0, 128, rowp + (hh & 1) * 128 + k0, 256, nullptr, nullptr, 1.0f, rowp + ((hh & 1) ^ 1) * 128 + k0, scr, lane); }
+    }
+    { bf16_t* wqn = (bf16_t*)(ws + WS_WQN);
+      for (int row = gw; row < 4 * D; row += NGW) { const float sck = args.in[18][row] * 0.04419417382415922f; const f32x4* xr = (const f32x4*)(args.in[20] + (size_t)row * D) + lane; u32x2* br = (u32x2*)(wqn + (size_t)row * D) + lane;
+#pragma unroll
+          for (int j = 0; j < 8; ++j) { const f32x4 v = xr[64 * j] * sck; u32x2 w; w.x = cvt_pk_bf16(v[0], v[1]); w.y = cvt_pk_bf16(v[2], v[3]); br[64 * j] = w; } } }
     { const float* x = args.in[0]; float* h = args.out; bf16_t* hb = (bf16_t*)(ws + WS_HB); float* part = (float*)(ws + WS_PART);
       for (int row = gw; row < M; row += NGW) { const f32x4* xr = (const f32x4*)(x + (size_t)row * D) + lane; f32x4 v[8]; float ss = 0.f;
 #pragma unroll
@@ -475,12 +525,15 @@
 typedef pg8::Sched<M,      2 * D,   D,   D,    D,      PD,            0,       0,   PD,             0,                0> ShLruIn;
 typedef pg8::Sched<M,      2 * D,   256, D,    256,    PD,            256 * 2, 1,   256 * 256 * 2,  0,                0> ShGates;
 typedef pg8::Sched<M,      D,       D,   D,    D,      PD,            0,       0,   PD,             0,                0> ShDD;
-typedef pg8::Sched<M,      NH*MEML, HD,  D,    4 * D,  PD,            HD * 2,  0,   HD * 2,         256 * 4 * D * 2,  4> ShScore;
-typedef pg8::Sched<M,      D,       256, 1024, MM,     256 * 1024 * 2, 256 * 2, 1,  256 * MM * 2,   256 * 2,          4> ShPV;
-typedef pg8::Sched<MM,     4 * D,   D,   D,    D,      PD,            0,       0,   PD,             0,                0> ShK;
-typedef pg8::Sched<4 * D,  MM,      D,   D,    D,      PD,            0,       0,   PD,             0,                0> ShV;
-
-#define PHASE_VARS() int tid = threadIdx.x; asm volatile("" : "+v"(tid)); unsigned char* ws = args.ws; asm volatile("" : "+s"(ws)); float* h = args.out; asm volatile("" : "+s"(h)); \
+typedef pg8::Sched<M,      NH*MEML, D,   D,    D,      PD,            0,       0,   256 * D * 2,    1024 * D * 2,     4> ShScore;
+typedef pg8::Sched<M,      D,       1024, 1024, 4096,  256 * 1024 * 2, 0,      0,   256 * 4096 * 2, 1024 * 2,         4> ShAO;
+typedef pg8::Sched<MM,     8 * D,   D,   D,    D,      PD,            0,       0,   PD,             0,                0> ShKV;
+
+__device__ __forceinline__ unsigned long long launder_u64(unsigned long long v) {
+    unsigned lo = (unsigned)v, hi = (unsigned)(v >> 32); asm volatile("" : "+v"(lo), "+v"(hi));
+    return ((unsigned long long)(unsigned)__builtin_amdgcn_readfirstlane(hi) << 32) | (unsigned)__builtin_amdgcn_readfirstlane(lo);
+}
+#define PHASE_VARS() int tid = threadIdx.x; asm volatile("" : "+v"(tid)); unsigned char* ws = (unsigned char*)launder_u64((unsigned long long)args.ws); float* h = (float*)launder_u64((unsigned long long)args.out); \
     bf16_t* hb = (bf16_t*)(ws + WS_HB); float* part = (float*)(ws + WS_PART); (void)tid; (void)h; (void)hb; (void)part
 __global__ void __launch_bounds__(512, 2) mk_fwd(Args args) {
     extern __shared__ __attribute__((aligned(16))) unsigned char lds_raw[];
@@ -501,26 +554,27 @@
 #endif
 
     if (do_pro) {
-        if (PH(0)) { PHASE_VARS(); prologue(args, lds, tid & 63, __builtin_amdgcn_readfirstlane(tid >> 6), bx, G); GRID_BAR(); }
+        if (PH(0)) { for (int rep = 0; rep < REP_PRO; ++rep) { PHASE_VARS(); prologue(args, lds, tid & 63, __builtin_amdgcn_readfirstlane(tid >> 6), bx, G); GRID_BAR(); } }
         if (PH(1)) {
-            PHASE_VARS(); const int G2 = G / 2;
-            if (bx < G2) { ShK S{(const char*)(ws + WS_MB), (const char*)(ws + WS_WK), G2, bx}; pg8::EpiPlain E{(bf16_t*)(ws + WS_KALL), 4 * D}; pg8::gemm_phase<pg8::EpiPlain, true>(lds, S, E); }
-            else { ShV S{(const char*)(ws + WS_WV), (const char*)(ws + WS_MB), G - G2, bx - G2}; pg8::EpiPlain E{(bf16_t*)(ws + WS_VTALL), MM}; pg8::gemm_phase<pg8::EpiPlain, true>(lds, S, E); }
+            PHASE_VARS(); ShKV S{(const char*)(ws + WS_MB), (const char*)(ws + WS_WK), G, bx}; pg8::EpiPlain E{(bf16_t*)(ws + WS_KV), 8 * D}; pg8::gemm_phase<pg8::EpiPlain, true>(lds, S, E); GRID_BAR(); }
+        if (PH(2)) {
+            { PHASE_VARS(); pg8::SchedG S{(const char*)(ws + WS_KV), (const char*)(ws + WS_WQN), G, bx}; pg8::EpiPlain E{(bf16_t*)(ws + WS_GALL), D}; pg8::gemm_phase<pg8::EpiPlain, true>(lds, S, E); }
+            { PHASE_VARS(); pg8::SchedH S{(const char*)(ws + WS_WO), (const char*)(ws + WS_KV), G, bx}; pg8::EpiPlain E{(bf16_t*)(ws + WS_HALL), 4096}; pg8::gemm_phase<pg8::EpiPlain, true>(lds, S, E); }
         }
     }
 #pragma unroll 1
     for (int s = s_lo; s < s_hi; ++s) {
         const int L = s >> 1, lw = s;
-        if (PH(0)) { PHASE_VARS(); ShGU S{(const char*)hb, (const char*)(ws + WS_WGU) + (size_t)lw * (2 * FF) * D * 2, G, bx};
+        if (PH(0)) for (int rep = 0; rep < REP_GU; ++rep) { PHASE_VARS(); ShGU S{(const char*)hb, (const char*)(ws + WS_WGU) + (size_t)lw * (2 * FF) * D * 2, G, bx};
             pg8::EpiSwiGLU E{(bf16_t*)(ws + WS_ACT), part};
             pg8::gemm_phase<pg8::EpiSwiGLU, true>(lds, S, E); GRID_BAR(); }
-        if (PH(1)) { PHASE_VARS(); ShDown S{(const char*)(ws + WS_ACT), (const char*)(ws + WS_WD) + (size_t)lw * D * FF * 2, G, bx};
-            pg8::EpiResid E{h, hb, part, 0.5f};
+        if (PH(1)) for (int rep = 0; rep < REP_DOWN; ++rep) { PHASE_VARS(); ShDown S{(const char*)(ws + WS_ACT), (const char*)(ws + WS_WD) + (size_t)lw * D * FF * 2, G, bx};
+            pg8::EpiResid E{h, hb, part, rep == 0 ? 0.5f : 0.0f};
             pg8::gemm_phase<pg8::EpiResid, true>(lds, S, E); GRID_BAR(); }
         if ((s & 1) == 0) {
             const int j = L >> 1;
             if ((L & 1) == 0) {
-                if (PH(2)) { PHASE_VARS(); bf16_t* pooled = (bf16_t*)(ws + WS_POOLED); LAS float* R = (LAS float*)lds;
+                if (PH(2)) for (int rep = 0; rep < REP_THIN; ++rep) { PHASE_VARS(); bf16_t* pooled = (bf16_t*)(ws + WS_POOLED); LAS float* R = (LAS float*)lds;
                     for (int blk = bx; blk < M / 64; blk += G) { const int t0 = blk * 64, seq0 = (t0 / SEQ) * SEQ;
                         if (tid < 79) { const int row = t0 - 15 + tid; float rs = 0.f;
                             if (row >= seq0) { const f32x4* p = (const f32x4*)(part + (size_t)row * 32); float sacc = 0.f;
@@ -545,26 +599,26 @@
                 if (PH(2)) { PHASE_VARS(); ShLruIn S{(const char*)hb, (const char*)(ws + WS_WIN) + (size_t)j * 4096 * D * 2, G, bx};
                     pg8::EpiLruIn E{(bf16_t*)(ws + WS_GG), (float*)(ws + WS_XR), part};
                     pg8::gemm_phase<pg8::EpiLruIn, true>(lds, S, E); GRID_BAR(); }
-                if (PH(3)) { PHASE_VARS(); const float* xr = (const float*)(ws + WS_XR); float* xc32 = (float*)(ws + WS_XC32); bf16_t* xcb = (bf16_t*)(ws + WS_XCB);
+                if (PH(3)) for (int rep = 0; rep < REP_THIN; ++rep) { PHASE_VARS(); const float* xr = (const float*)(ws + WS_XR); bf16_t* xcb = (bf16_t*)(ws + WS_XCB);
                     const float* cw = args.in[10] + (size_t)j * 4 * D + 4 * tid; const f32x4 w0 = *(const f32x4*)cw, w1 = *(const f32x4*)(cw + D), w2 = *(const f32x4*)(cw + 2 * D), w3 = *(const f32x4*)(cw + 3 * D);
                     const f32x4 cb = *(const f32x4*)(args.in[11] + (size_t)j * D + 4 * tid);
                     for (int blk = bx; blk < M / 64; blk += G) { const int t0 = blk * 64, seq0 = (t0 / SEQ) * SEQ; const float* xp = xr + 4 * tid; const f32x4 z = (f32x4){0.f, 0.f, 0.f, 0.f};
                         f32x4 x0 = t0 > seq0 ? *(const f32x4*)(xp + (size_t)(t0 - 3) * D) : z, x1 = t0 > seq0 ? *(const f32x4*)(xp + (size_t)(t0 - 2) * D) : z, x2 = t0 > seq0 ? *(const f32x4*)(xp + (size_t)(t0 - 1) * D) : z;
 #pragma unroll 8
                         for (int t = t0; t < t0 + 64; ++t) { const f32x4 x3 = *(const f32x4*)(xp + (size_t)t * D); const f32x4 o = cb + x0 * w0 + x1 * w1 + x2 * w2 + x3 * w3;
-                            *(f32x4*)(xc32 + (size_t)t * D + 4 * tid) = o; u32x2 pk; pk.x = cvt_pk_bf16(o[0], o[1]); pk.y = cvt_pk_bf16(o[2], o[3]); *(u32x2*)(xcb + (size_t)t * D + 4 * tid) = pk;
+                            u32x2 pk; pk.x = cvt_pk_bf16(o[0], o[1]); pk.y = cvt_pk_bf16(o[2], o[3]); *(u32x2*)(xcb + (size_t)t * D + 4 * tid) = pk;
                             x0 = x1; x1 = x2; x2 = x3; } }
                     GRID_BAR(); }
                 if (PH(4)) { PHASE_VARS(); ShGates S{(const char*)(ws + WS_XCB), (const char*)(ws + WS_WGATE) + (size_t)j * 4096 * 256 * 2, G, bx};
-                    pg8::EpiGates E{(float*)(ws + WS_XR), (float*)(ws + WS_BT), (const float*)(ws + WS_XC32), args.in[13] + (size_t)j * D, args.in[15] + (size_t)j * D, (const float*)(ws + WS_SP) + (size_t)j * D};
+                    pg8::EpiGates E{(float*)(ws + WS_XR), (float*)(ws + WS_BT), (const bf16_t*)(ws + WS_XCB), args.in[13] + (size_t)j * D, args.in[15] + (size_t)j * D, (const float*)(ws + WS_SP) + (size_t)j * D};
                     pg8::gemm_phase<pg8::EpiGates, true>(lds, S, E); GRID_BAR(); }
-                if (PH(5)) { PHASE_VARS(); const float* av = (const float*)(ws + WS_XR); const float* bv = (const float*)(ws + WS_BT); float* chA = (float*)(ws + WS_CHA); float* chB = (float*)(ws + WS_CHB);
+                if (PH(5)) for (int rep = 0; rep < REP_THIN; ++rep) { PHASE_VARS(); const float* av = (const float*)(ws + WS_XR); const float* bv = (const float*)(ws + WS_BT); float* chA = (float*)(ws + WS_CHA); float* chB = (float*)(ws + WS_CHB);
                     for (int blk = bx; blk < M / 64; blk += G) { const int t0 = blk * 64; f32x4 Ap = (f32x4){1.f, 1.f, 1.f, 1.f}, Hs = (f32x4){0.f, 0.f, 0.f, 0.f};
 #pragma unroll 8
                         for (int t = t0; t < t0 + 64; ++t) { const f32x4 a4 = *(const f32x4*)(av + (size_t)t * D + 4 * tid), b4 = *(const f32x4*)(bv + (size_t)t * D + 4 * tid); Hs = a4 * Hs + b4; Ap = Ap * a4; }
                         *(f32x4*)(chA + (size_t)blk * D + 4 * tid) = Ap; *(f32x4*)(chB + (size_t)blk * D + 4 * tid) = Hs; }
                     GRID_BAR(); }
-                if (PH(6)) { PHASE_VARS(); const float* av = (const float*)(ws + WS_XR); const float* bv = (const float*)(ws + WS_BT); const float* chA = (const float*)(ws + WS_CHA); const float* chB = (const float*)(ws + WS_CHB);
+                if (PH(6)) for (int rep = 0; rep < REP_THIN; ++rep) { PHASE_VARS(); const float* av = (const float*)(ws + WS_XR); const float* bv = (const float*)(ws + WS_BT); const float* chA = (const float*)(ws + WS_CHA); const float* chB = (const float*)(ws + WS_CHB);
                     const bf16_t* gg = (const bf16_t*)(ws + WS_GG); bf16_t* yb = (bf16_t*)(ws + WS_XCB);
                     for (int blk = bx; blk < M / 64; blk += G) { const int t0 = blk * 64, c0 = (blk / 64) * 64; f32x4 Hs = (f32x4){0.f, 0.f, 0.f, 0.f};
                         for (int c = c0; c < blk; ++c) { const f32x4 a4 = *(const f32x4*)(chA + (size_t)c * D + 4 * tid), b4 = *(const f32x4*)(chB + (size_t)c * D + 4 * tid); Hs = a4 * Hs + b4; }
@@ -578,17 +632,11 @@
                     pg8::EpiResid E{h, hb, part, 1.0f};
                     pg8::gemm_phase<pg8::EpiResid, true>(lds, S, E); GRID_BAR(); }
             }
-            if (PH(8)) { PHASE_VARS(); ShDD S{(const char*)hb, (const char*)(ws + WS_WQ) + (size_t)L * D * D * 2, G, bx};
-                pg8::EpiRowScale E{(bf16_t*)(ws + WS_Q), D, part};
-                pg8::gemm_phase<pg8::EpiRowScale, true>(lds, S, E); GRID_BAR(); }
-            if (PH(9)) { PHASE_VARS(); ShScore S{(const char*)(ws + WS_Q), (const char*)(ws + WS_KALL) + (size_t)L * D * 2, G, bx};
-                pg8::EpiSoftmax E{(bf16_t*)(ws + WS_P)};
+            if (PH(8)) { PHASE_VARS(); ShScore S{(const char*)hb, (const char*)(ws + WS_GALL) + (size_t)L * 4096 * D * 2, G, bx};
+                pg8::EpiSoftmax E{(bf16_t*)(ws + WS_P), part};
                 pg8::gemm_phase<pg8::EpiSoftmax, false>(lds, S, E); GRID_BAR(); }
-            if (PH(10)) { PHASE_VARS(); ShPV S{(const char*)(ws + WS_P), (const char*)(ws + WS_VTALL) + (size_t)L * D * MM * 2, G, bx};
-                pg8::EpiPlain E{(bf16_t*)(ws + WS_O), D};
-                pg8::gemm_phase<pg8::EpiPlain, true>(lds, S, E); GRID_BAR(); }
-            if (PH(11)) { PHASE_VARS(); ShDD S{(const char*)(ws + WS_O), (const char*)(ws + WS_WO) + (size_t)L * D * D * 2, G, bx};
-                pg8::EpiResid E{h, hb, part, 1.0f};
+            if (PH(9)) for (int rep = 0; rep < REP_RES2K; ++rep) { PHASE_VARS(); ShAO S{(const char*)(ws + WS_P), (const char*)(ws + WS_HALL) + (size_t)L * D * 4096 * 2, G, bx};
+                pg8::EpiResid E{h, hb, part, rep == 0 ? 1.0f : 0.0f};
                 pg8::gemm_phase<pg8::EpiResid, true>(lds, S, E); GRID_BAR(); }
         }
     }
@@ -623,11 +671,11 @@
     hipLaunchKernelGGL(mk_fwd, dim3(grid), dim3(512), LDS_BYTES, stream, a);
 #else
     auto launch = [&](int s, int p) { a.step = s; a.phase = p; hipLaunchKernelGGL(mk_fwd, dim3(grid), dim3(512), LDS_BYTES, stream, a); };
-    launch(-1, 0); launch(-1, 1);
+    launch(-1, 0); launch(-1, 1); launch(-1, 2);
     for (int s = 0; s < 8; ++s) { launch(s, 0); launch(s, 1);
         if ((s & 1) == 0) { const int L = s >> 1;
             if ((L & 1) == 0) { launch(s, 2); launch(s, 3); } else { for (int p = 2; p <= 7; ++p) launch(s, p); }
-            for (int p = 8; p <= 11; ++p) launch(s, p); } }
+            for (int p = 8; p <= 9; ++p) launch(s, p); } }
     launch(8, 0);
 #endif
     const hipError_t le = hipPeekAtLastError();
```

After: 11.20 ms. 1.07x faster.
